# Optimization experiments

Measured on AMD Instinct MI355X. Metric: run time of the kernel, lower is better.

The kernel has to match this reference:

```python
import jax, jax.numpy as jnp
from jax import lax

D_MODEL = 1024
BATCH = 8
SEQ = 4096
DEPTH = 1

CTX_LEN = 256
GRID_W = 64
EPS = 1e-6
N_MOD = 6

A_WIDTH = D_MODEL
A_GROUPS = 8
A_GROUP_DIM = A_WIDTH // A_GROUPS
A_CHUNK = 128

B_HEADS = 4
B_DK = D_MODEL // 2 // B_HEADS
B_DV = D_MODEL // B_HEADS
B_QK_WIDTH = B_HEADS * B_DK
B_V_WIDTH = B_HEADS * B_DV
GATE_RANK = 16
GATE_TEMP = 16.0
GLA_CHUNK = 64

D_FF = ((8 * D_MODEL // 3 + 255) // 256) * 256

IN_SIZES = (A_WIDTH, A_WIDTH, B_QK_WIDTH, B_QK_WIDTH, B_V_WIDTH, B_V_WIDTH,
            GATE_RANK, GATE_RANK, D_MODEL, D_MODEL)


def _split_offsets():
    offs, acc = [], 0
    for s in IN_SIZES[:-1]:
        acc += s
        offs.append(acc)
    return offs


def _rmsnorm(x, g):
    xf = x.astype(jnp.float32)
    y = xf * lax.rsqrt(jnp.mean(xf * xf, axis=-1, keepdims=True) + EPS)
    return (y * g.astype(jnp.float32)).astype(x.dtype)


def _layernorm(x, g, b):
    xf = x.astype(jnp.float32)
    mu = jnp.mean(xf, axis=-1, keepdims=True)
    xc = xf - mu
    y = xc * lax.rsqrt(jnp.mean(xc * xc, axis=-1, keepdims=True) + EPS)
    return (y * g.astype(jnp.float32) + b.astype(jnp.float32)).astype(x.dtype)


def _modulate(xn, shift, scale):
    return xn * (1 + scale) + shift


def _chunk_mlp(u, v, n_chunks, ln_v_g, ln_v_b, w_spatial, b_spatial):
    B, T, _ = u.shape
    u = jax.nn.gelu(u, approximate=False)
    v = _layernorm(jax.nn.gelu(v, approximate=False), ln_v_g, ln_v_b)
    vc = v.reshape(B, n_chunks, A_CHUNK, A_GROUPS, A_GROUP_DIM)
    mixed = jnp.einsum('gpq,bnqgc->bnpgc', w_spatial, vc) + jnp.transpose(b_spatial)[:, :, None]
    return u * mixed.reshape(B, T, A_WIDTH)


def _gla_heads(q, k, v, af, ab, w_af, b_af, w_ab, b_ab):
    B, T, _ = q.shape
    f32 = jnp.float32
    q = q.astype(f32).reshape(B, T, B_HEADS, B_DK) * (B_DK ** -0.5)
    k = k.astype(f32).reshape(B, T, B_HEADS, B_DK)
    v = v.astype(f32).reshape(B, T, B_HEADS, B_DV)
    lf = (jax.nn.log_sigmoid((af @ w_af + b_af).astype(f32)) / GATE_TEMP).reshape(B, T, B_HEADS, B_DK)
    lb = (jax.nn.log_sigmoid((ab @ w_ab + b_ab).astype(f32)) / GATE_TEMP).reshape(B, T, B_HEADS, B_DK)
    return q, k, v, lf, lb


def _gla_scan(q, k, v, log_a, s0):
    B, T, H, DK = q.shape
    DV = v.shape[-1]
    n = T // GLA_CHUNK

    def to_chunks(t):
        return jnp.moveaxis(t.reshape(B, n, GLA_CHUNK, H, t.shape[-1]), 1, 0)

    mask = jnp.tril(jnp.ones((GLA_CHUNK, GLA_CHUNK), dtype=bool))

    def step(s, xs):
        qc, kc, vc, gc = xs
        b = jnp.cumsum(gc, axis=1)
        b_last = b[:, -1]
        q_dec = qc * jnp.exp(b)
        k_inv = kc * jnp.exp(-b)
        k_state = kc * jnp.exp(b_last[:, None] - b)
        o_inter = jnp.einsum('bchk,bhkv->bchv', q_dec, s)
        att = jnp.where(mask, jnp.einsum('bihk,bjhk->bhij', q_dec, k_inv), 0.0)
        o_intra = jnp.einsum('bhij,bjhv->bihv', att, vc)
        s_new = jnp.exp(b_last)[..., None] * s + jnp.einsum('bchk,bchv->bhkv', k_state, vc)
        return s_new, o_inter + o_intra

    s_fin, o = lax.scan(step, s0, (to_chunks(q), to_chunks(k), to_chunks(v), to_chunks(log_a)))
    o = jnp.moveaxis(o, 0, 1).reshape(B, T, H, DV)
    return o, s_fin


def _gla_out(o, r, gla_norm_g, dtype):
    B, T = o.shape[0], o.shape[1]
    o = o * lax.rsqrt(jnp.mean(o * o, axis=-1, keepdims=True) + EPS)
    o = o.reshape(B, T, B_V_WIDTH) * gla_norm_g.astype(jnp.float32)
    return o.astype(dtype) * jax.nn.silu(r)


def _token_mixer(h_lat, h_ctx, w_in, ln_v_g, ln_v_b, w_spatial, b_spatial,
                 w_alpha_f, b_alpha_f, w_alpha_b, b_alpha_b, gla_norm_g,
                 w_branch_a, w_branch_b, w_out, with_ctx_out):
    offs = _split_offsets()
    u_l, v_l, q_l, k_l, vv_l, r_l, af_l, ab_l, ga_l, gb_l = jnp.split(h_lat @ w_in, offs, axis=-1)
    u_c, v_c, q_c, k_c, vv_c, r_c, af_c, ab_c, ga_c, gb_c = jnp.split(h_ctx @ w_in, offs, axis=-1)
    B = h_lat.shape[0]

    ql, kl, vl, lfl, lbl = _gla_heads(q_l, k_l, vv_l, af_l, ab_l, w_alpha_f, b_alpha_f, w_alpha_b, b_alpha_b)
    qc, kc, vc, lfc, lbc = _gla_heads(q_c, k_c, vv_c, af_c, ab_c, w_alpha_f, b_alpha_f, w_alpha_b, b_alpha_b)
    s0 = jnp.zeros((B, B_HEADS, B_DK, B_DV), jnp.float32)
    fl = lambda t: jnp.flip(t, axis=1)
    o_cf, s_cf = _gla_scan(qc, kc, vc, lfc, s0)
    o_lf, _ = _gla_scan(ql, kl, vl, lfl, s_cf)
    o_cb, s_cb = _gla_scan(fl(qc), fl(kc), fl(vc), fl(lbc), s0)
    o_lb, _ = _gla_scan(fl(ql), fl(kl), fl(vl), fl(lbl), s_cb)
    b_lat = _gla_out(o_lf + fl(o_lb), r_l, gla_norm_g, h_lat.dtype)

    rows = h_lat.shape[1] // GRID_W
    a_lat = _chunk_mlp(u_l, v_l, rows // (A_CHUNK // GRID_W), ln_v_g, ln_v_b, w_spatial, b_spatial)

    def merge(a_out, b_out, ga, gb):
        y = jax.nn.sigmoid(ga) * (a_out @ w_branch_a) + jax.nn.sigmoid(gb) * (b_out @ w_branch_b)
        return y @ w_out

    out_lat = merge(a_lat, b_lat, ga_l, gb_l)
    if not with_ctx_out:
        return out_lat, None
    b_ctx = _gla_out(o_cf + fl(o_cb), r_c, gla_norm_g, h_ctx.dtype)
    a_ctx = _chunk_mlp(u_c, v_c, h_ctx.shape[1] // A_CHUNK, ln_v_g, ln_v_b, w_spatial, b_spatial)
    return out_lat, merge(a_ctx, b_ctx, ga_c, gb_c)


def _swiglu(h, w_ffn_in, w_ffn_out):
    a, g = jnp.split(h @ w_ffn_in, 2, axis=-1)
    return (jax.nn.silu(g) * a) @ w_ffn_out


def setup_inputs(seed: int = 0) -> dict:
    key = jax.random.key(seed)
    ks = jax.random.split(key, 24)
    f32 = jnp.float32
    nrm = lambda k, shape, s: jax.random.normal(k, shape, f32) * s
    L, D = DEPTH, D_MODEL
    return {
        "x": nrm(ks[0], (BATCH, SEQ, D), 1.0),
        "c": nrm(ks[1], (BATCH, D), 1.0),
        "ctx": nrm(ks[2], (BATCH, CTX_LEN, D), 1.0),
        "c_ctx": nrm(ks[3], (D,), 1.0),
        "w_ada": nrm(ks[4], (L, D, N_MOD * D), 0.5 * D ** -0.5),
        "b_ada": nrm(ks[5], (L, N_MOD * D), 0.02),
        "norm1_g": 1.0 + nrm(ks[6], (L, D), 0.02),
        "w_in": nrm(ks[7], (L, D, sum(IN_SIZES)), D ** -0.5),
        "ln_v_g": 1.0 + nrm(ks[8], (L, A_WIDTH), 0.02),
        "ln_v_b": nrm(ks[9], (L, A_WIDTH), 0.02),
        "w_spatial": nrm(ks[10], (L, A_GROUPS, A_CHUNK, A_CHUNK), A_CHUNK ** -0.5),
        "b_spatial": 1.0 + nrm(ks[11], (L, A_GROUPS, A_CHUNK), 0.02),
        "w_alpha_f": nrm(ks[12], (L, GATE_RANK, B_QK_WIDTH), GATE_RANK ** -0.5),
        "b_alpha_f": nrm(ks[13], (L, B_QK_WIDTH), 0.02),
        "w_alpha_b": nrm(ks[14], (L, GATE_RANK, B_QK_WIDTH), GATE_RANK ** -0.5),
        "b_alpha_b": nrm(ks[15], (L, B_QK_WIDTH), 0.02),
        "gla_norm_g": 1.0 + nrm(ks[16], (L, B_V_WIDTH), 0.02),
        "w_branch_a": nrm(ks[17], (L, A_WIDTH, D), A_WIDTH ** -0.5),
        "w_branch_b": nrm(ks[18], (L, B_V_WIDTH, D), B_V_WIDTH ** -0.5),
        "w_out": nrm(ks[19], (L, D, D), D ** -0.5),
        "norm2_g": 1.0 + nrm(ks[20], (L, D), 0.02),
        "w_ffn_in": nrm(ks[21], (L, D, 2 * D_FF), D ** -0.5),
        "w_ffn_out": nrm(ks[22], (L, D_FF, D), D_FF ** -0.5),
        "final_norm_g": 1.0 + nrm(ks[23], (D,), 0.02),
    }


def reference(x, c, ctx, c_ctx, w_ada, b_ada, norm1_g, w_in, ln_v_g, ln_v_b, w_spatial, b_spatial,
              w_alpha_f, b_alpha_f, w_alpha_b, b_alpha_b, gla_norm_g, w_branch_a, w_branch_b,
              w_out, norm2_g, w_ffn_in, w_ffn_out, final_norm_g):
    for l in range(DEPTH):
        update_ctx = l < DEPTH - 1
        mod = jnp.split((jax.nn.silu(c) @ w_ada[l] + b_ada[l])[:, None, :], N_MOD, axis=-1)
        mod_c = jnp.split(jax.nn.silu(c_ctx) @ w_ada[l] + b_ada[l], N_MOD, axis=-1)
        sh1, sc1, g1, sh2, sc2, g2 = mod
        sh1c, sc1c, g1c, sh2c, sc2c, g2c = mod_c

        h_lat = _modulate(_rmsnorm(x, norm1_g[l]), sh1, sc1)
        h_ctx = _modulate(_rmsnorm(ctx, norm1_g[l]), sh1c, sc1c)
        mix_l, mix_c = _token_mixer(h_lat, h_ctx, w_in[l], ln_v_g[l], ln_v_b[l], w_spatial[l], b_spatial[l],
                                    w_alpha_f[l], b_alpha_f[l], w_alpha_b[l], b_alpha_b[l], gla_norm_g[l],
                                    w_branch_a[l], w_branch_b[l], w_out[l], update_ctx)
        x = x + g1 * mix_l
        x = x + g2 * _swiglu(_modulate(_rmsnorm(x, norm2_g[l]), sh2, sc2), w_ffn_in[l], w_ffn_out[l])
        if update_ctx:
            ctx = ctx + g1c * mix_c
            ctx = ctx + g2c * _swiglu(_modulate(_rmsnorm(ctx, norm2_g[l]), sh2c, sc2c), w_ffn_in[l], w_ffn_out[l])
    return _rmsnorm(x, final_norm_g)
```

## Files before the change

### kernel.hip

```cpp
#include <hip/hip_runtime.h>
#include <stdint.h>
#include <cstdio>

typedef unsigned short bf16;
__device__ __forceinline__ float bf2f(bf16 v) { return __uint_as_float(((unsigned)v) << 16); }
__device__ __forceinline__ bf16 f2bf(float f) { unsigned u = __float_as_uint(f); u += 0x7fffu + ((u >> 16) & 1u); return (bf16)(u >> 16); }

constexpr int NB = 8, T = 4096, D = 1024, TC = 256;
constexpr int ML = NB * T;
constexpr int MC = NB * TC;
constexpr int M = ML + MC;
constexpr int NH = 4, DK = 128, DV = 256, QKW = 512, VW = 1024, RANK = 16;
constexpr int DFF = 2816, NIN = 7200;
constexpr float EPS = 1e-6f;
constexpr int C_U = 0, C_VA = 1024, C_Q = 2048, C_K = 2560, C_VV = 3072, C_R = 4096, C_AF = 5120, C_GA = 5152, C_GB = 6176;

constexpr size_t MiB = 1u << 20;
constexpr size_t WS_CTL = 0;
constexpr size_t WS_ROWSS = 256 * 1024, WS_ROWSS2 = 512 * 1024;
constexpr size_t WS_MOD = 1 * MiB;
constexpr size_t WS_CV = WS_MOD + 256 * 1024;
constexpr size_t WS_LNST = 2 * MiB;
constexpr size_t WS_GV2 = WS_MOD + 512 * 1024;
constexpr size_t WS_WSPF = 3 * MiB;
constexpr size_t WS_WT1A = 4 * MiB;
constexpr size_t WS_WTVV = WS_WT1A + 1280 * 1024 * 2;
constexpr size_t WS_WT1B = WS_WTVV + 2 * MiB;
constexpr size_t WS_WTVA = WS_WT1B + 8 * MiB;
constexpr size_t WS_WTA = WS_WTVA + 2 * MiB, WS_WTB = WS_WTA + 2 * MiB, WS_WTO = WS_WTB + 2 * MiB;
constexpr size_t WS_WTF1 = WS_WTO + 2 * MiB;
constexpr size_t WS_WTF2 = WS_WTF1 + 11 * MiB;
static_assert(WS_WTF2 + (size_t)1024 * 2816 * 2 <= 48 * MiB, "weights region");
constexpr size_t WS_H = 48 * MiB;
constexpr size_t WS_Q = 116 * MiB;
constexpr size_t WS_K = 148 * MiB;
constexpr size_t WS_AF = 182 * MiB;
constexpr size_t WS_VVT = 188 * MiB;
constexpr size_t WS_PKG = 256 * MiB;
constexpr size_t WS_OF = 423 * MiB;
constexpr size_t WS_OB = 116 * MiB;
constexpr size_t WS_U = 188 * MiB;
constexpr size_t WS_GVT = 256 * MiB;
constexpr size_t WS_R = 320 * MiB;
constexpr size_t WS_Y1 = 256 * MiB;
constexpr size_t WS_Y = 48 * MiB;
constexpr size_t WS_X1 = 384 * MiB;
constexpr size_t WS_A2 = 116 * MiB;
constexpr size_t WS_HB = 180 * MiB;
constexpr size_t WS_END = 512 * MiB;

__global__ void nv_transpose(const float* __restrict__ W, int K, int ldw, int col0, int ncols, bf16* __restrict__ WT) {
    __shared__ float tile[32][33];
    const int k0 = blockIdx.y * 32, n0 = blockIdx.x * 32, tx = threadIdx.x & 31, ty = threadIdx.x >> 5;
    for (int i = ty; i < 32; i += 8) tile[i][tx] = W[(size_t)(k0 + i) * ldw + col0 + n0 + tx];
    __syncthreads();
    for (int i = ty; i < 32; i += 8) WT[(size_t)(n0 + i) * K + k0 + tx] = f2bf(tile[tx][i]);
}
__global__ void nv_zero_bf16(bf16* p, size_t n) { for (size_t i = (size_t)blockIdx.x * blockDim.x + threadIdx.x; i < n; i += (size_t)gridDim.x * blockDim.x) p[i] = 0; }

__global__ void nv_ada(const float* __restrict__ c, const float* __restrict__ cctx, const float* __restrict__ w_ada, const float* __restrict__ b_ada, float* __restrict__ MOD) {
    __shared__ float s[9][1024];
    for (int i = threadIdx.x; i < 9 * 1024; i += blockDim.x) { const int r = i >> 10, k = i & 1023; const float v = r < 8 ? c[r * 1024 + k] : cctx[k]; s[r][k] = v / (1.f + expf(-v)); }
    __syncthreads();
    const int n = blockIdx.x * blockDim.x + threadIdx.x;
    float acc[9];
    for (int r = 0; r < 9; ++r) acc[r] = 0.f;
    for (int k = 0; k < 1024; ++k) { const float w = w_ada[(size_t)k * 6144 + n];
#pragma unroll
        for (int r = 0; r < 9; ++r) acc[r] += s[r][k] * w; }
    for (int r = 0; r < 9; ++r) MOD[r * 6144 + n] = acc[r] + b_ada[n];
}

__device__ __forceinline__ float wave_sum(float v) {
#pragma unroll
    for (int o = 1; o < 64; o <<= 1) v += __shfl_xor(v, o);
    return v;
}
__global__ void nv_modnorm(const float* __restrict__ xl, const float* __restrict__ xc, const float* __restrict__ g, const float* __restrict__ MOD, int shoff, int scoff, bf16* __restrict__ out, int nrows, int pad_) {
    const int row = blockIdx.x * (blockDim.x >> 6) + (threadIdx.x >> 6), lane = threadIdx.x & 63;
    if (row >= nrows) return;
    const float* xr = row < ML ? xl + (size_t)row * D : xc + (size_t)(row - ML) * D;
    const int mr = row < ML ? row / T : 8;
    float v[16]; float ss = 0.f;
#pragma unroll
    for (int j = 0; j < 16; ++j) { v[j] = xr[lane + 64 * j]; ss += v[j] * v[j]; }
    const float rstd = rsqrtf(wave_sum(ss) * (1.f / D) + EPS);
#pragma unroll
    for (int j = 0; j < 16; ++j) { const int cidx = lane + 64 * j; const float y = v[j] * rstd * g[cidx];
        out[(size_t)row * D + cidx] = f2bf(y * (1.f + MOD[mr * 6144 + scoff + cidx]) + MOD[mr * 6144 + shoff + cidx]); }
}

template <class Epi, bool DUAL>
__global__ void __launch_bounds__(256) nv_gemm(const bf16* __restrict__ A, const bf16* __restrict__ Bt, int Mrows, int N, int K, int pad_, Epi epi) {
    __shared__ float As[32][65], Bs[32][65], Bs2[DUAL ? 32 : 1][65];
    const int tid = threadIdx.x, tx = tid & 15, ty = tid >> 4;
    const int m0 = blockIdx.y * 64, n0 = blockIdx.x * 64;
    float acc[4][4], acc2[4][4];
#pragma unroll
    for (int i = 0; i < 4; ++i)
#pragma unroll
        for (int j = 0; j < 4; ++j) { acc[i][j] = 0.f; acc2[i][j] = 0.f; }
    const int lr = tid >> 2, lk = (tid & 3) * 8;
    const int am = m0 + lr, bn = n0 + lr < N ? n0 + lr : N - 1;
    const bf16* ap = A + (size_t)am * K + lk;
    const bf16* bp = Bt + (size_t)epi.brow(bn) * K + lk;
    const bf16* bp2 = DUAL ? Bt + (size_t)epi.brow2(bn) * K + lk : bp;
    for (int k0 = 0; k0 < K; k0 += 32) {
        const uint4 av = *(const uint4*)(ap + k0), bv = *(const uint4*)(bp + k0);
        const unsigned aw[4] = {av.x, av.y, av.z, av.w}, bw[4] = {bv.x, bv.y, bv.z, bv.w};
#pragma unroll
        for (int j = 0; j < 4; ++j) { As[lk + 2 * j][lr] = __uint_as_float(aw[j] << 16); As[lk + 2 * j + 1][lr] = __uint_as_float(aw[j] & 0xffff0000u);
                                      Bs[lk + 2 * j][lr] = __uint_as_float(bw[j] << 16); Bs[lk + 2 * j + 1][lr] = __uint_as_float(bw[j] & 0xffff0000u); }
        if (DUAL) { const uint4 cv = *(const uint4*)(bp2 + k0); const unsigned cw[4] = {cv.x, cv.y, cv.z, cv.w};
#pragma unroll
            for (int j = 0; j < 4; ++j) { Bs2[lk + 2 * j][lr] = __uint_as_float(cw[j] << 16); Bs2[lk + 2 * j + 1][lr] = __uint_as_float(cw[j] & 0xffff0000u); } }
        __syncthreads();
#pragma unroll 8
        for (int k = 0; k < 32; ++k) {
            float a[4], b[4], b2[4];
#pragma unroll
            for (int i = 0; i < 4; ++i) { a[i] = As[k][ty * 4 + i]; b[i] = Bs[k][tx * 4 + i]; b2[i] = DUAL ? Bs2[k][tx * 4 + i] : 0.f; }
#pragma unroll
            for (int i = 0; i < 4; ++i)
#pragma unroll
                for (int j = 0; j < 4; ++j) { acc[i][j] += a[i] * b[j]; if (DUAL) acc2[i][j] += a[i] * b2[j]; }
        }
        __syncthreads();
    }
#pragma unroll
    for (int i = 0; i < 4; ++i)
#pragma unroll
        for (int j = 0; j < 4; ++j) { const int m = m0 + ty * 4 + i, n = n0 + tx * 4 + j; if (m < Mrows && n < N) epi(m, n, acc[i][j], acc2[i][j]); }
}
__device__ __forceinline__ float gelu_erf(float v) { return 0.5f * v * (1.f + erff(v * 0.70710678118654752f)); }
__device__ __forceinline__ float sigmoidf_(float v) { return 1.f / (1.f + expf(-v)); }
struct EpBase { __device__ int brow(int n) const { return n; } __device__ int brow2(int n) const { return n; } };
struct EpQ : EpBase { bf16* O; int ld; float sc; __device__ void operator()(int m, int n, float a, float) const { O[(size_t)m * ld + n] = f2bf(a * sc); } };
struct EpF32 : EpBase { float* O; int ld; int pad; __device__ void operator()(int m, int n, float a, float) const { O[(size_t)m * ld + n] = a; } };
struct EpT : EpBase { bf16* O; int ld; int act; __device__ void operator()(int m, int n, float a, float) const { O[(size_t)n * ld + m] = f2bf(act ? gelu_erf(a) : a); } };
struct EpAct : EpBase { bf16* O; int ld; int act; __device__ void operator()(int m, int n, float a, float) const { float v = act == 1 ? gelu_erf(a) : act == 2 ? a * sigmoidf_(a) : sigmoidf_(a); O[(size_t)m * ld + n] = f2bf(v); } };
struct EpY1 : EpBase { const bf16* G; float* Y1; __device__ void operator()(int m, int n, float a, float) const { Y1[(size_t)m * D + n] = bf2f(G[(size_t)m * D + n]) * a; } };
struct EpY : EpBase { const bf16* G; const float* Y1; bf16* Y; __device__ void operator()(int m, int n, float a, float) const { Y[(size_t)m * D + n] = f2bf(Y1[(size_t)m * D + n] + bf2f(G[(size_t)m * D + n]) * a); } };
struct EpRes : EpBase { const float* X; const float* MOD; float* O; int goff; int pad; __device__ void operator()(int m, int n, float a, float) const { O[(size_t)m * D + n] = X[(size_t)m * D + n] + MOD[(m / T) * 6144 + goff + n] * a; } };
struct EpSwi { bf16* O; __device__ int brow(int n) const { return 256 * (n >> 7) + (n & 127); } __device__ int brow2(int n) const { return 256 * (n >> 7) + 128 + (n & 127); }
    __device__ void operator()(int m, int n, float a, float g) const { O[(size_t)m * DFF + n] = f2bf(a * (g * sigmoidf_(g))); } };

__global__ void __launch_bounds__(256) nv_gla(const bf16* __restrict__ Q, const bf16* __restrict__ Kb, const float* __restrict__ AF, const bf16* __restrict__ VVT,
                                              const float* __restrict__ w_af, const float* __restrict__ b_af, const float* __restrict__ w_ab, const float* __restrict__ b_ab,
                                              bf16* __restrict__ OF, bf16* __restrict__ OB) {
    const int dir = blockIdx.x & 1, h = (blockIdx.x >> 1) & 3, b = blockIdx.x >> 3, tid = threadIdx.x;
    __shared__ float sa[128], sk[128], sq[128], wl[16][128], bl[128];
    const float* wsrc = dir ? w_ab : w_af; const float* bsrc = dir ? b_ab : b_af;
    for (int i = tid; i < 16 * 128; i += 256) wl[i >> 7][i & 127] = wsrc[(i >> 7) * QKW + h * DK + (i & 127)];
    if (tid < 128) bl[tid] = bsrc[h * DK + tid];
    float S[128];
#pragma unroll
    for (int i = 0; i < 128; ++i) S[i] = 0.f;
    bf16* O = dir ? OB : OF;
    const bf16* vrow = VVT + (size_t)(h * DV + tid) * M;
    __syncthreads();
    for (int step = 0; step < TC + T; ++step) {
        const bool isctx = step < TC;
        int row;
        if (isctx) row = ML + b * TC + (dir ? TC - 1 - step : step);
        else { const int t = step - TC; row = b * T + (dir ? T - 1 - t : t); }
        if (tid < 128) {
            float z = bl[tid];
#pragma unroll
            for (int r = 0; r < 16; ++r) z += AF[(size_t)row * 32 + dir * 16 + r] * wl[r][tid];
            const float ls = fminf(z, 0.f) - log1pf(expf(-fabsf(z)));
            sa[tid] = expf(ls * (1.f / 16.f));
            sk[tid] = bf2f(Kb[(size_t)row * QKW + h * DK + tid]);
            sq[tid] = isctx ? 0.f : bf2f(Q[(size_t)row * QKW + h * DK + tid]);
        }
        const float v = bf2f(vrow[row]);
        __syncthreads();
        float o = 0.f;
#pragma unroll
        for (int i = 0; i < 128; ++i) { S[i] = sa[i] * S[i] + sk[i] * v; o += sq[i] * S[i]; }
        if (!isctx) O[(size_t)row * VW + h * DV + tid] = f2bf(o);
        __syncthreads();
    }
}

__global__ void nv_lnstat(const bf16* __restrict__ GVT, float* __restrict__ ST) {
    const int t = blockIdx.x * blockDim.x + threadIdx.x;
    float s = 0.f, s2 = 0.f;
    for (int c = 0; c < 1024; ++c) { const float v = bf2f(GVT[(size_t)c * ML + t]); s += v; }
    const float mean = s * (1.f / 1024.f);
    for (int c = 0; c < 1024; ++c) { const float d = bf2f(GVT[(size_t)c * ML + t]) - mean; s2 += d * d; }
    ST[2 * t] = mean; ST[2 * t + 1] = rsqrtf(s2 * (1.f / 1024.f) + EPS);
}
__global__ void __launch_bounds__(256) nv_chunkmlp(bf16* __restrict__ U, const bf16* __restrict__ GVT, const float* __restrict__ ST, const float* __restrict__ lng, const float* __restrict__ lnb,
                                                   const float* __restrict__ wsp, const float* __restrict__ bsp) {
    extern __shared__ float vt[];
    const int ch = blockIdx.x, g = blockIdx.y, tok0 = ch * 128, tid = threadIdx.x;
    for (int i = tid; i < 128 * 128; i += 256) { const int c = i >> 7, q = i & 127; const int cc = g * 128 + c;
        const float v = bf2f(GVT[(size_t)cc * ML + tok0 + q]);
        vt[q * 128 + c] = (v - ST[2 * (tok0 + q)]) * ST[2 * (tok0 + q) + 1] * lng[cc] + lnb[cc]; }
    __syncthreads();
    const int c = tid & 127;
    for (int p = tid >> 7; p < 128; p += 2) {
        float acc = 0.f;
        const float* wr = wsp + ((size_t)g * 128 + p) * 128;
        for (int q = 0; q < 128; ++q) acc += wr[q] * vt[q * 128 + c];
        acc += bsp[g * 128 + p];
        const size_t o = (size_t)(tok0 + p) * D + g * 128 + c;
        U[o] = f2bf(bf2f(U[o]) * acc);
    }
}
__global__ void nv_glaout(bf16* __restrict__ OF, const bf16* __restrict__ OB, const bf16* __restrict__ R, const float* __restrict__ gain) {
    const int w = blockIdx.x * (blockDim.x >> 6) + (threadIdx.x >> 6), lane = threadIdx.x & 63;
    const int row = w >> 2, h = w & 3;
    float v[4]; float ss = 0.f;
#pragma unroll
    for (int j = 0; j < 4; ++j) { const size_t o = (size_t)row * VW + h * DV + lane + 64 * j; v[j] = bf2f(OF[o]) + bf2f(OB[o]); ss += v[j] * v[j]; }
    const float rstd = rsqrtf(wave_sum(ss) * (1.f / DV) + EPS);
#pragma unroll
    for (int j = 0; j < 4; ++j) { const int cidx = h * DV + lane + 64 * j; const size_t o = (size_t)row * VW + cidx; OF[o] = f2bf(v[j] * rstd * gain[cidx] * bf2f(R[o])); }
}
__global__ void nv_finalnorm(float* __restrict__ X, const float* __restrict__ g) {
    const int row = blockIdx.x * (blockDim.x >> 6) + (threadIdx.x >> 6), lane = threadIdx.x & 63;
    float v[16]; float ss = 0.f;
#pragma unroll
    for (int j = 0; j < 16; ++j) { v[j] = X[(size_t)row * D + lane + 64 * j]; ss += v[j] * v[j]; }
    const float rstd = rsqrtf(wave_sum(ss) * (1.f / D) + EPS);
#pragma unroll
    for (int j = 0; j < 16; ++j) X[(size_t)row * D + lane + 64 * j] = v[j] * rstd * g[lane + 64 * j];
}


namespace pg8 {
#define PG8_LAS __attribute__((address_space(3)))
typedef unsigned short bf16_t;
typedef short bf16x8 __attribute__((ext_vector_type(8)));
typedef float f32x4 __attribute__((ext_vector_type(4)));
typedef float f32x2 __attribute__((ext_vector_type(2)));
typedef unsigned u32x4 __attribute__((ext_vector_type(4)));
constexpr int BM = 256, BK = 64, HALF = 128, HTB = HALF * BK * 2, STAGE_BYTES = 8 * HTB;
__host__ __device__ __forceinline__ int lds_byte(int r, int c) { const int st = (r >> 4) * 2 + (c >> 5), rr = r & 15, cc = c & 31, ob = rr * 64 + cc * 2; return st * 1024 + (ob ^ (((ob >> 9) & 1) << 5)); }
__host__ __device__ __forceinline__ void stage_rc(int b, int& R, int& C) { const int st = b / 1024, sb = b % 1024, swz = sb ^ (((sb >> 9) & 1) << 5); R = (st >> 1) * 16 + swz / 64; C = (st & 1) * 32 + (swz % 64) / 2; }
__host__ __device__ __forceinline__ int perm32(int rho) { const int n = rho >> 4, i = rho & 15; return 8 * (i >> 2) + 4 * n + (i & 3); }
struct Unit { const char* pA; const char* pB; char* pO; int ldc, act, aux, pm, pn; };
__device__ __forceinline__ unsigned cvt_pk_bf16(float lo, float hi) { typedef __bf16 v2bf __attribute__((ext_vector_type(2))); typedef float v2f __attribute__((ext_vector_type(2)));
    const v2f x = {lo, hi}; const v2bf y = __builtin_convertvector(x, v2bf); return __builtin_bit_cast(unsigned, y); }
__device__ __forceinline__ f32x2 gelu_pk(f32x2 v) {
    const f32x2 av = __builtin_elementwise_abs(v), d = av * 0.2316418882f + 1.0f;
    f32x2 t; t.x = __builtin_amdgcn_rcpf(d.x); t.y = __builtin_amdgcn_rcpf(d.y);
    f32x2 q = t * 0.5307027145f + (-0.7265760135f); q = q * t + 0.7107068705f; q = q * t + (-0.142248368f); q = q * t + 0.127414796f; q = q * t;
    const f32x2 s = (v * v) * (-0.72134752044f);
    f32x2 e; e.x = __builtin_amdgcn_exp2f(s.x); e.y = __builtin_amdgcn_exp2f(s.y);
    const f32x2 m = v * (q * e), r = v - m;
    f32x2 o; o.x = v.x < 0.f ? m.x : r.x; o.y = v.y < 0.f ? m.y : r.y; return o;
}
__device__ __forceinline__ float sigm(float x) { return __builtin_amdgcn_rcpf(1.0f + __builtin_amdgcn_exp2f(x * -1.44269504089f)); }
__device__ __forceinline__ int xcd_remap(int L, int nwg) { const int q = nwg / 8, r = nwg % 8, xcd = L % 8, off = L / 8; return (xcd < r ? xcd * (q + 1) : r * (q + 1) + (xcd - r) * q) + off; }

template <class Epi, class Sched, bool ALIGN_EPI, bool SP2>
__device__ __forceinline__ void gemm_phase(PG8_LAS unsigned char* lds, const int K, const Sched& S, const Epi& E) {
    const int tid = threadIdx.x, wid = __builtin_amdgcn_readfirstlane(tid >> 6), lane = tid & 63, wr = wid >> 2, wc = wid & 3, fr = lane & 15, fq = lane >> 4;
    const int nt = K / BK;
    unsigned voffA[2], voffB[2];
#pragma unroll
    for (int i = 0; i < 2; ++i) { int R, C; stage_rc(tid * 16 + i * 8192, R, C); const int Rb = (R & ~31) + perm32(R & 31);
        voffA[i] = (unsigned)(R * K + C) * 2u; voffB[i] = (unsigned)(Rb * K + C) * 2u; }
    const size_t kstep = (size_t)(BK * 2);
    const size_t hstep = (size_t)HALF * K * 2;
    const unsigned ldsw = (unsigned)wid * 1024u;
    const int aoff = lds_byte(wr * 64 + fr, fq * 8), boff = lds_byte(wc * 32 + fr, fq * 8);
#define PG8_SA(b, h) (((b) * 2 + (h)) * HTB)
#define PG8_SB(b, h) ((4 + (b) * 2 + (h)) * HTB)
#define PG8_STAGE(bufoff, gbase, voff) do { _Pragma("unroll") for (int _i = 0; _i < 2; ++_i) \
        __builtin_amdgcn_global_load_lds((const unsigned*)((const char*)(gbase) + (voff)[_i]), (PG8_LAS unsigned*)(lds + (bufoff) + ldsw + _i * 8192), 16, 0, 0); } while (0)
#define PG8_LDA(dst, b, h) do { _Pragma("unroll") for (int m = 0; m < 4; ++m) _Pragma("unroll") for (int k = 0; k < 2; ++k) dst[m][k] = *(const PG8_LAS bf16x8*)(lds + PG8_SA(b, h) + aoff + m * 2048 + k * 1024); } while (0)
#define PG8_LDB(dst, b, h) do { _Pragma("unroll") for (int n = 0; n < 2; ++n) _Pragma("unroll") for (int k = 0; k < 2; ++k) dst[n][k] = *(const PG8_LAS bf16x8*)(lds + PG8_SB(b, h) + boff + n * 2048 + k * 1024); } while (0)
#define PG8_MMA(ai, bj, At, Bt) do { __builtin_amdgcn_s_setprio(1); _Pragma("unroll") for (int m = 0; m < 4; ++m) _Pragma("unroll") for (int n = 0; n < 2; ++n) _Pragma("unroll") for (int k = 0; k < 2; ++k) \
        acc[ai][bj][m][n] = __builtin_amdgcn_mfma_f32_16x16x32_bf16(Bt[n][k], At[m][k], acc[ai][bj][m][n], 0, 0, 0); __builtin_amdgcn_s_setprio(0); } while (0)
#define PG8_WAIT_V(n) asm volatile("s_waitcnt vmcnt(" #n ")" ::: "memory")
#define PG8_WAIT_L(n) asm volatile("s_waitcnt lgkmcnt(" #n ")" ::: "memory")
#define PG8_BAR __builtin_amdgcn_s_barrier()
#define PG8_SCHED __builtin_amdgcn_sched_barrier(0)
    Unit cur, nxt; int ui = 0;
    if (!S.next(0, cur)) return;
    f32x4 acc[2][2][4][2];
#pragma unroll
    for (int a = 0; a < 2; ++a)
#pragma unroll
        for (int b = 0; b < 2; ++b)
#pragma unroll
            for (int m = 0; m < 4; ++m)
#pragma unroll
                for (int n = 0; n < 2; ++n) acc[a][b][m][n] = (f32x4){0.f, 0.f, 0.f, 0.f};
    bf16x8 At[4][2], B0[2][2], B1[2][2];
    const char* cA = cur.pA; const char* cB = cur.pB;
    if constexpr (SP2) {
        PG8_STAGE(PG8_SB(0, 0), cB, voffB); PG8_STAGE(PG8_SB(0, 1), cB + hstep, voffB); PG8_STAGE(PG8_SA(0, 0), cA, voffA); PG8_STAGE(PG8_SA(0, 1), cA + hstep, voffA);
        if (wr == 1) PG8_BAR;
        PG8_WAIT_V(2); PG8_BAR;
        PG8_STAGE(PG8_SB(1, 0), cB + kstep, voffB); PG8_STAGE(PG8_SA(1, 0), cA + kstep, voffA); PG8_STAGE(PG8_SB(1, 1), cB + hstep + kstep, voffB);
        PG8_WAIT_V(6); PG8_BAR;
    } else {
        PG8_STAGE(PG8_SB(0, 0), cB, voffB); PG8_STAGE(PG8_SA(0, 0), cA, voffA); PG8_STAGE(PG8_SB(0, 1), cB + hstep, voffB); PG8_STAGE(PG8_SA(0, 1), cA + hstep, voffA);
        if (wr == 1) PG8_BAR;
        PG8_WAIT_V(4); PG8_BAR;
        PG8_STAGE(PG8_SB(1, 0), cB + kstep, voffB); PG8_STAGE(PG8_SA(1, 0), cA + kstep, voffA); PG8_STAGE(PG8_SB(1, 1), cB + hstep + kstep, voffB);
        PG8_WAIT_V(6); PG8_BAR;
    }
    for (;;) {
        const bool has_next = S.next(ui + 1, nxt);
        const char* nA = has_next ? nxt.pA : cA; const char* nB = has_next ? nxt.pB : cB;
        for (int t = 0; t < nt; t += 2) {
            const bool last = (t == nt - 2);
            const char* a1 = cA + (size_t)(t + 1) * kstep;
            const char* a2 = last ? nA : cA + (size_t)(t + 2) * kstep; const char* b2 = last ? nB : cB + (size_t)(t + 2) * kstep;
            const char* a3 = a2 + kstep; const char* b3 = b2 + kstep;
            if constexpr (SP2) {
            PG8_LDB(B0, 0, 0); PG8_LDB(B1, 0, 1); PG8_SCHED; PG8_LDA(At, 0, 0); PG8_STAGE(PG8_SA(1, 1), a1 + hstep, voffA);
            PG8_WAIT_V(8); PG8_WAIT_L(0); PG8_BAR; PG8_MMA(0, 0, At, B0); PG8_MMA(0, 1, At, B1); PG8_BAR; PG8_SCHED;
            PG8_LDA(At, 0, 1); PG8_STAGE(PG8_SB(0, 0), b2, voffB); PG8_STAGE(PG8_SB(0, 1), b2 + hstep, voffB); PG8_STAGE(PG8_SA(0, 0), a2, voffA);
            PG8_WAIT_V(8); PG8_WAIT_L(0); PG8_BAR; PG8_MMA(1, 0, At, B0); PG8_MMA(1, 1, At, B1); PG8_BAR; PG8_SCHED;
            PG8_LDB(B0, 1, 0); PG8_LDB(B1, 1, 1); PG8_SCHED; PG8_LDA(At, 1, 0); PG8_STAGE(PG8_SA(0, 1), a2 + hstep, voffA);
            PG8_WAIT_V(8); PG8_WAIT_L(0); PG8_BAR; PG8_MMA(0, 0, At, B0); PG8_MMA(0, 1, At, B1); PG8_BAR; PG8_SCHED;
            PG8_LDA(At, 1, 1); PG8_STAGE(PG8_SB(1, 0), b3, voffB); PG8_STAGE(PG8_SB(1, 1), b3 + hstep, voffB); PG8_STAGE(PG8_SA(1, 0), a3, voffA);
            PG8_WAIT_V(8); PG8_WAIT_L(0); PG8_BAR; PG8_MMA(1, 0, At, B0); PG8_MMA(1, 1, At, B1); PG8_BAR; PG8_SCHED;
            } else {
            PG8_LDB(B0, 0, 0); PG8_SCHED; PG8_LDA(At, 0, 0); PG8_STAGE(PG8_SA(1, 1), a1 + hstep, voffA);
            PG8_WAIT_L(8); PG8_BAR; PG8_WAIT_L(0); PG8_MMA(0, 0, At, B0); PG8_BAR; PG8_SCHED;
            PG8_LDB(B1, 0, 1); PG8_STAGE(PG8_SB(0, 0), b2, voffB);
            PG8_BAR; PG8_WAIT_L(0); PG8_MMA(0, 1, At, B1); PG8_BAR;
            PG8_LDA(At, 0, 1); PG8_STAGE(PG8_SA(0, 0), a2, voffA);
            PG8_BAR; PG8_WAIT_L(0); PG8_MMA(1, 0, At, B0); PG8_BAR; PG8_SCHED;
            PG8_STAGE(PG8_SB(0, 1), b2 + hstep, voffB);
            PG8_WAIT_V(6); PG8_BAR; PG8_MMA(1, 1, At, B1); PG8_BAR;
            PG8_LDB(B0, 1, 0); PG8_SCHED; PG8_LDA(At, 1, 0); PG8_STAGE(PG8_SA(0, 1), a2 + hstep, voffA);
            PG8_WAIT_L(8); PG8_BAR; PG8_WAIT_L(0); PG8_MMA(0, 0, At, B0); PG8_BAR; PG8_SCHED;
            PG8_LDB(B1, 1, 1); PG8_STAGE(PG8_SB(1, 0), b3, voffB);
            PG8_BAR; PG8_WAIT_L(0); PG8_MMA(0, 1, At, B1); PG8_BAR;
            PG8_LDA(At, 1, 1); PG8_STAGE(PG8_SA(1, 0), a3, voffA);
            PG8_BAR; PG8_WAIT_L(0); PG8_MMA(1, 0, At, B0); PG8_BAR; PG8_SCHED;
            PG8_STAGE(PG8_SB(1, 1), b3 + hstep, voffB);
            PG8_WAIT_V(6); PG8_BAR; PG8_MMA(1, 1, At, B1); PG8_BAR;
            }
        }
        if constexpr (ALIGN_EPI) { if (wr == 0) PG8_BAR; }
        E(acc, cur, wr, wc, fr, fq);
        if (!has_next) break;
#pragma unroll
        for (int a = 0; a < 2; ++a)
#pragma unroll
            for (int b = 0; b < 2; ++b)
#pragma unroll
                for (int m = 0; m < 4; ++m)
#pragma unroll
                    for (int n = 0; n < 2; ++n) acc[a][b][m][n] = (f32x4){0.f, 0.f, 0.f, 0.f};
        cur = nxt; cA = nA; cB = nB; ++ui;
        if constexpr (ALIGN_EPI) { if (wr == 1) PG8_BAR; }
    }
    PG8_WAIT_V(0);
    if constexpr (!ALIGN_EPI) { if (wr == 0) PG8_BAR; }
    PG8_BAR;
#undef PG8_SA
#undef PG8_SB
#undef PG8_STAGE
#undef PG8_LDA
#undef PG8_LDB
#undef PG8_MMA
#undef PG8_WAIT_V
#undef PG8_WAIT_L
#undef PG8_BAR
#undef PG8_SCHED
}

enum Act { ACT_NONE = 0, ACT_GELU = 1, ACT_SILU = 2, ACT_SIGM = 3, ACT_QSC = 4, ACT_AF32 = 5 };
struct EpiAct {
    template <int ACT> __device__ __forceinline__ void run(const f32x4 (&acc)[2][2][4][2], const Unit& u, int r0, int c0) const {
        bf16_t* O = (bf16_t*)u.pO;
#pragma unroll
        for (int ai = 0; ai < 2; ++ai)
#pragma unroll
            for (int m = 0; m < 4; ++m) { bf16_t* rowp = O + (size_t)(r0 + ai * HALF + m * 16) * u.ldc + c0;
#pragma unroll
                for (int bj = 0; bj < 2; ++bj) { f32x4 v0 = acc[ai][bj][m][0], v1 = acc[ai][bj][m][1];
                    if (ACT == ACT_GELU) { f32x2 a = gelu_pk((f32x2){v0[0], v0[1]}), b = gelu_pk((f32x2){v0[2], v0[3]}), c = gelu_pk((f32x2){v1[0], v1[1]}), d = gelu_pk((f32x2){v1[2], v1[3]});
                        v0 = (f32x4){a.x, a.y, b.x, b.y}; v1 = (f32x4){c.x, c.y, d.x, d.y}; }
                    if (ACT == ACT_SILU) {
#pragma unroll
                        for (int j = 0; j < 4; ++j) { v0[j] = v0[j] * sigm(v0[j]); v1[j] = v1[j] * sigm(v1[j]); } }
                    if (ACT == ACT_SIGM) {
#pragma unroll
                        for (int j = 0; j < 4; ++j) { v0[j] = sigm(v0[j]); v1[j] = sigm(v1[j]); } }
                    if (ACT == ACT_QSC) { v0 = v0 * 0.08838834764831845f; v1 = v1 * 0.08838834764831845f; }
                    u32x4 w; w.x = cvt_pk_bf16(v0[0], v0[1]); w.y = cvt_pk_bf16(v0[2], v0[3]); w.z = cvt_pk_bf16(v1[0], v1[1]); w.w = cvt_pk_bf16(v1[2], v1[3]);
                    *(u32x4*)(rowp + bj * HALF) = w; } }
    }
    __device__ __forceinline__ void operator()(const f32x4 (&acc)[2][2][4][2], const Unit& u, int wr, int wc, int fr, int fq) const {
        const int r0 = wr * 64 + fr, c0 = wc * 32 + 8 * fq;
        switch (u.act) {
        case ACT_NONE: run<ACT_NONE>(acc, u, r0, c0); break;
        case ACT_GELU: run<ACT_GELU>(acc, u, r0, c0); break;
        case ACT_SILU: run<ACT_SILU>(acc, u, r0, c0); break;
        case ACT_SIGM: run<ACT_SIGM>(acc, u, r0, c0); break;
        case ACT_QSC:  run<ACT_QSC>(acc, u, r0, c0); break;
        default:
            if (wc == 0) { float* O = (float*)u.pO;
#pragma unroll
                for (int ai = 0; ai < 2; ++ai)
#pragma unroll
                    for (int m = 0; m < 4; ++m) { float* rowp = O + (size_t)(r0 + ai * HALF + m * 16) * u.ldc + 8 * fq;
                        *(f32x4*)rowp = acc[ai][0][m][0]; *(f32x4*)(rowp + 4) = acc[ai][0][m][1]; } }
            break;
        }
    }
};
struct EpiY1 { const bf16_t* G; float* Y1;
    __device__ __forceinline__ void operator()(const f32x4 (&acc)[2][2][4][2], const Unit& u, int wr, int wc, int fr, int fq) const {
        const size_t o0 = (size_t)(u.pm * BM + wr * 64 + fr) * 1024 + u.pn * BM + wc * 32 + 8 * fq;
#pragma unroll
        for (int ai = 0; ai < 2; ++ai)
#pragma unroll
            for (int m = 0; m < 4; ++m)
#pragma unroll
                for (int bj = 0; bj < 2; ++bj) { const size_t o = o0 + (size_t)(ai * HALF + m * 16) * 1024 + bj * HALF;
                    const u32x4 g = *(const u32x4*)(G + o);
                    f32x4 v0 = acc[ai][bj][m][0], v1 = acc[ai][bj][m][1];
                    v0[0] *= __uint_as_float(g.x << 16); v0[1] *= __uint_as_float(g.x & 0xffff0000u); v0[2] *= __uint_as_float(g.y << 16); v0[3] *= __uint_as_float(g.y & 0xffff0000u);
                    v1[0] *= __uint_as_float(g.z << 16); v1[1] *= __uint_as_float(g.z & 0xffff0000u); v1[2] *= __uint_as_float(g.w << 16); v1[3] *= __uint_as_float(g.w & 0xffff0000u);
                    *(f32x4*)(Y1 + o) = v0; *(f32x4*)(Y1 + o + 4) = v1; }
    }
};
struct EpiY { const bf16_t* G; const float* Y1; bf16_t* Y;
    __device__ __forceinline__ void operator()(const f32x4 (&acc)[2][2][4][2], const Unit& u, int wr, int wc, int fr, int fq) const {
        const size_t o0 = (size_t)(u.pm * BM + wr * 64 + fr) * 1024 + u.pn * BM + wc * 32 + 8 * fq;
#pragma unroll
        for (int ai = 0; ai < 2; ++ai)
#pragma unroll
            for (int m = 0; m < 4; ++m)
#pragma unroll
                for (int bj = 0; bj < 2; ++bj) { const size_t o = o0 + (size_t)(ai * HALF + m * 16) * 1024 + bj * HALF;
                    const u32x4 g = *(const u32x4*)(G + o); const f32x4 y0 = *(const f32x4*)(Y1 + o), y1 = *(const f32x4*)(Y1 + o + 4);
                    f32x4 v0 = acc[ai][bj][m][0], v1 = acc[ai][bj][m][1];
                    v0[0] = y0[0] + v0[0] * __uint_as_float(g.x << 16); v0[1] = y0[1] + v0[1] * __uint_as_float(g.x & 0xffff0000u); v0[2] = y0[2] + v0[2] * __uint_as_float(g.y << 16); v0[3] = y0[3] + v0[3] * __uint_as_float(g.y & 0xffff0000u);
                    v1[0] = y1[0] + v1[0] * __uint_as_float(g.z << 16); v1[1] = y1[1] + v1[1] * __uint_as_float(g.z & 0xffff0000u); v1[2] = y1[2] + v1[2] * __uint_as_float(g.w << 16); v1[3] = y1[3] + v1[3] * __uint_as_float(g.w & 0xffff0000u);
                    u32x4 w; w.x = cvt_pk_bf16(v0[0], v0[1]); w.y = cvt_pk_bf16(v0[2], v0[3]); w.z = cvt_pk_bf16(v1[0], v1[1]); w.w = cvt_pk_bf16(v1[2], v1[3]);
                    *(u32x4*)(Y + o) = w; }
    }
};
struct EpiRes { const float* X; const float* MOD; float* O; int goff;
    __device__ __forceinline__ void operator()(const f32x4 (&acc)[2][2][4][2], const Unit& u, int wr, int wc, int fr, int fq) const {
        const int cb = u.pn * BM + wc * 32 + 8 * fq; const size_t o0 = (size_t)(u.pm * BM + wr * 64 + fr) * 1024 + cb;
        const float* gp = MOD + ((u.pm * BM) / T) * 6144 + goff + cb;
        f32x4 g[2][2];
#pragma unroll
        for (int bj = 0; bj < 2; ++bj) { g[bj][0] = *(const f32x4*)(gp + bj * HALF); g[bj][1] = *(const f32x4*)(gp + bj * HALF + 4); }
#pragma unroll
        for (int ai = 0; ai < 2; ++ai)
#pragma unroll
            for (int m = 0; m < 4; ++m)
#pragma unroll
                for (int bj = 0; bj < 2; ++bj) { const size_t o = o0 + (size_t)(ai * HALF + m * 16) * 1024 + bj * HALF;
                    const f32x4 x0 = *(const f32x4*)(X + o), x1 = *(const f32x4*)(X + o + 4);
                    *(f32x4*)(O + o) = x0 + g[bj][0] * acc[ai][bj][m][0]; *(f32x4*)(O + o + 4) = x1 + g[bj][1] * acc[ai][bj][m][1]; }
    }
};
struct EpiSwi { bf16_t* HBp;
    __device__ __forceinline__ void operator()(const f32x4 (&acc)[2][2][4][2], const Unit& u, int wr, int wc, int fr, int fq) const {
        const size_t o0 = (size_t)(u.pm * BM + wr * 64 + fr) * DFF + u.pn * HALF + wc * 32 + 8 * fq;
#pragma unroll
        for (int ai = 0; ai < 2; ++ai)
#pragma unroll
            for (int m = 0; m < 4; ++m) { const f32x4 a0 = acc[ai][0][m][0], a1 = acc[ai][0][m][1], g0 = acc[ai][1][m][0], g1 = acc[ai][1][m][1]; f32x4 v0, v1;
#pragma unroll
                for (int j = 0; j < 4; ++j) { v0[j] = a0[j] * g0[j] * sigm(g0[j]); v1[j] = a1[j] * g1[j] * sigm(g1[j]); }
                u32x4 w; w.x = cvt_pk_bf16(v0[0], v0[1]); w.y = cvt_pk_bf16(v0[2], v0[3]); w.z = cvt_pk_bf16(v1[0], v1[1]); w.w = cvt_pk_bf16(v1[2], v1[3]);
                *(u32x4*)(HBp + o0 + (size_t)(ai * HALF + m * 16) * DFF) = w; }
    }
};

struct EpiRes2 { const float* X; const float* MOD; const float* GV2; float* X1; bf16_t* A2; unsigned long long* ROWSS;
    __device__ __forceinline__ void operator()(const f32x4 (&acc)[2][2][4][2], const Unit& u, int wr, int wc, int fr, int fq) const {
        const int cb = u.pn * BM + wc * 32 + 8 * fq, bidx = (u.pm * BM) / T; const int r0 = u.pm * BM + wr * 64 + fr; const size_t o0 = (size_t)r0 * 1024 + cb;
        const float* gp = MOD + bidx * 6144 + 2048 + cb; const float* vp = GV2 + bidx * 1024 + cb;
        f32x4 g[2][2], gv[2][2];
#pragma unroll
        for (int bj = 0; bj < 2; ++bj) { g[bj][0] = *(const f32x4*)(gp + bj * HALF); g[bj][1] = *(const f32x4*)(gp + bj * HALF + 4); gv[bj][0] = *(const f32x4*)(vp + bj * HALF); gv[bj][1] = *(const f32x4*)(vp + bj * HALF + 4); }
#pragma unroll
        for (int ai = 0; ai < 2; ++ai)
#pragma unroll
            for (int m = 0; m < 4; ++m) { float ss = 0.f;
#pragma unroll
                for (int bj = 0; bj < 2; ++bj) { const size_t o = o0 + (size_t)(ai * HALF + m * 16) * 1024 + bj * HALF;
                    const f32x4 x0 = *(const f32x4*)(X + o) + g[bj][0] * acc[ai][bj][m][0], x1 = *(const f32x4*)(X + o + 4) + g[bj][1] * acc[ai][bj][m][1];
                    *(f32x4*)(X1 + o) = x0; *(f32x4*)(X1 + o + 4) = x1;
                    ss += (x0[0] * x0[0] + x0[1] * x0[1]) + (x0[2] * x0[2] + x0[3] * x0[3]) + (x1[0] * x1[0] + x1[1] * x1[1]) + (x1[2] * x1[2] + x1[3] * x1[3]);
                    const f32x4 a0 = x0 * gv[bj][0], a1 = x1 * gv[bj][1];
                    u32x4 w; w.x = cvt_pk_bf16(a0[0], a0[1]); w.y = cvt_pk_bf16(a0[2], a0[3]); w.z = cvt_pk_bf16(a1[0], a1[1]); w.w = cvt_pk_bf16(a1[2], a1[3]);
                    *(u32x4*)(A2 + o) = w; }
                ss += __shfl_xor(ss, 16); ss += __shfl_xor(ss, 32);
                if (fq == 0) atomicAdd(ROWSS + r0 + ai * HALF + m * 16, (unsigned long long)(ss * 1073741824.0f)); }
    }
};
struct EpiSwi2 { bf16_t* HBp; const unsigned long long* ROWSS; const float* CV;
    __device__ __forceinline__ void operator()(const f32x4 (&acc)[2][2][4][2], const Unit& u, int wr, int wc, int fr, int fq) const {
        const int r0 = u.pm * BM + wr * 64 + fr, cc = u.pn * HALF + wc * 32 + 8 * fq, bidx = (u.pm * BM) / T;
        const size_t o0 = (size_t)r0 * DFF + cc;
        const float* cp = CV + bidx * (2 * DFF) + cc;
        const f32x4 ca0 = *(const f32x4*)cp, ca1 = *(const f32x4*)(cp + 4), cg0 = *(const f32x4*)(cp + DFF), cg1 = *(const f32x4*)(cp + DFF + 4);
#pragma unroll
        for (int ai = 0; ai < 2; ++ai)
#pragma unroll
            for (int m = 0; m < 4; ++m) { const float rs = __builtin_amdgcn_rsqf((float)ROWSS[r0 + ai * HALF + m * 16] * (1.0f / (1073741824.0f * 1024.0f)) + EPS);
                const f32x4 a0 = acc[ai][0][m][0] * rs + ca0, a1 = acc[ai][0][m][1] * rs + ca1, g0 = acc[ai][1][m][0] * rs + cg0, g1 = acc[ai][1][m][1] * rs + cg1; f32x4 v0, v1;
#pragma unroll
                for (int j = 0; j < 4; ++j) { v0[j] = a0[j] * g0[j] * sigm(g0[j]); v1[j] = a1[j] * g1[j] * sigm(g1[j]); }
                u32x4 w; w.x = cvt_pk_bf16(v0[0], v0[1]); w.y = cvt_pk_bf16(v0[2], v0[3]); w.z = cvt_pk_bf16(v1[0], v1[1]); w.w = cvt_pk_bf16(v1[2], v1[3]);
                *(u32x4*)(HBp + o0 + (size_t)(ai * HALF + m * 16) * DFF) = w; }
    }
};
struct OrderGrid { const char* A; const char* Bt; int nM, nN, K, G, c;
    __device__ __forceinline__ bool next(int i, Unit& u) const {
        const int nwg = nM * nN; const long L = (long)i * G + c; if (L >= nwg) return false;
        const int w = xcd_remap((int)L, nwg);
        const int nig = 8 * nN, gid = w / nig, fm = gid * 8, gsz = (nM - fm) < 8 ? (nM - fm) : 8;
        u.pm = fm + ((w % nig) % gsz); u.pn = (w % nig) / gsz;
        u.pA = A + (size_t)u.pm * 256 * K * 2; u.pB = Bt + (size_t)u.pn * 256 * K * 2; u.pO = nullptr; u.ldc = 0; u.act = 0; u.aux = 0; return true;
    }
};
struct Order1A { const char* H; const char* WT1A; const char* WTVV; char* Q; char* Kb; char* AFp; char* VVT; int G, c;
    __device__ __forceinline__ bool next(int i, Unit& u) const {
        constexpr int NWG = 1208; const long L = (long)i * G + c; if (L >= NWG) return false;
        int w = xcd_remap((int)L, NWG);
        int tok, col; bool swapped;
        if (w < 640) { const int gid = w / 40, r = w % 40; tok = gid * 8 + (r & 7); col = r >> 3; swapped = false; }
        else if (w < 1152) { w -= 640; const int gid = w / 32, r = w & 31; tok = gid * 8 + (r & 7); col = r >> 3; swapped = true; }
        else if (w < 1176) { w -= 1152; tok = 128 + (w & 7); col = 2 + (w >> 3); swapped = false; }
        else { w -= 1176; tok = 128 + (w & 7); col = w >> 3; swapped = true; }
        u.pm = tok; u.pn = col; u.aux = 0;
        const char* hp = H + (size_t)tok * 256 * 1024 * 2;
        if (swapped) { u.pA = WTVV + (size_t)col * 256 * 1024 * 2; u.pB = hp; u.pO = VVT + ((size_t)(col * 256) * M + tok * 256) * 2; u.ldc = M; u.act = ACT_NONE; }
        else { u.pA = hp; u.pB = WT1A + (size_t)col * 256 * 1024 * 2;
            if (col < 2) { u.pO = Q + ((size_t)(tok * 256) * QKW + col * 256) * 2; u.ldc = QKW; u.act = ACT_QSC; }
            else if (col < 4) { u.pO = Kb + ((size_t)(tok * 256) * QKW + (col - 2) * 256) * 2; u.ldc = QKW; u.act = ACT_NONE; }
            else { u.pO = AFp + (size_t)(tok * 256) * 32 * 4; u.ldc = 32; u.act = ACT_AF32; } }
        return true;
    }
};
struct Order1B { const char* H; const char* WT1B; const char* WTVA; char* U; char* R; char* GA; char* GB; char* GVT; int G, c;
    __device__ __forceinline__ bool next(int i, Unit& u) const {
        constexpr int NWG = 2560; const long L = (long)i * G + c; if (L >= NWG) return false;
        int w = xcd_remap((int)L, NWG);
        u.aux = 0;
        if (w < 2048) { const int gid = w >> 7, r = w & 127, tok = gid * 8 + (r & 7), col = r >> 3; u.pm = tok; u.pn = col;
            u.pA = H + (size_t)tok * 256 * 1024 * 2; u.pB = WT1B + (size_t)col * 256 * 1024 * 2; u.ldc = 1024;
            const int seg = col >> 2; const long long dR = R - U, dGA = GA - U, dGB = GB - U;
            const long long dsel = (seg == 1 ? dR : 0ll) + (seg == 2 ? dGA : 0ll) + (seg == 3 ? dGB : 0ll);
            u.act = seg == 0 ? ACT_GELU : seg == 1 ? ACT_SILU : ACT_SIGM;
            u.pO = U + dsel + ((size_t)(tok * 256) * 1024 + (col & 3) * 256) * 2; }
        else { w -= 2048; const int gid = w >> 5, r = w & 31, tok = gid * 8 + (r & 7), ch = r >> 3; u.pm = tok; u.pn = ch;
            u.pA = WTVA + (size_t)ch * 256 * 1024 * 2; u.pB = H + (size_t)tok * 256 * 1024 * 2; u.pO = GVT + ((size_t)(ch * 256) * ML + tok * 256) * 2; u.ldc = ML; u.act = ACT_GELU; }
        return true;
    }
};
}

#define LAS __attribute__((address_space(3)))

namespace gla {
typedef short bf16x8 __attribute__((ext_vector_type(8)));
typedef float f32x4 __attribute__((ext_vector_type(4)));
typedef unsigned u32x4 __attribute__((ext_vector_type(4)));
typedef unsigned u32x2 __attribute__((ext_vector_type(2)));
constexpr int PKG_L_BYTES = 41984, PKG_C_BYTES = 17408, OFF_EL = 0, OFF_KS = 1024, OFF_QD = 17408, OFF_AT = 33792;
constexpr size_t WS_PKGC = 487 * MiB;
static_assert(WS_PKG + (size_t)64 * 64 * PKG_L_BYTES <= WS_OF && WS_PKGC + (size_t)64 * 4 * PKG_C_BYTES <= WS_END, "package regions");
constexpr float LOG2E = 1.44269504088896f;
__device__ __forceinline__ unsigned cvt_pk(float lo, float hi) { typedef __bf16 v2bf __attribute__((ext_vector_type(2))); typedef float v2f __attribute__((ext_vector_type(2)));
    const v2f x = {lo, hi}; const v2bf y = __builtin_convertvector(x, v2bf); return __builtin_bit_cast(unsigned, y); }
__device__ __forceinline__ float bfr(float f) { return __uint_as_float((__float_as_uint(f) + 0x7fffu + ((__float_as_uint(f) >> 16) & 1u)) & 0xffff0000u); }
__device__ __forceinline__ char* pkg_ptr(unsigned char* ws, int seq, int ch) {
    return ch < 4 ? (char*)ws + WS_PKGC + (size_t)(seq * 4 + ch) * PKG_C_BYTES : (char*)ws + WS_PKG + (size_t)(seq * 64 + (ch - 4)) * PKG_L_BYTES;
}
#define GLA_BAR() do { asm volatile("s_waitcnt lgkmcnt(0)" ::: "memory"); __builtin_amdgcn_s_barrier(); asm volatile("" ::: "memory"); } while (0)

__device__ __forceinline__ void prepass_phase(LAS unsigned char* lds, unsigned char* ws, const float* w_af, const float* b_af, const float* w_ab, const float* b_ab, int G, int c) {
    const int tid = threadIdx.x, w = __builtin_amdgcn_readfirstlane(tid >> 6), lane = tid & 63, lc = lane & 15, lg = lane >> 4;
    LAS float* B2 = (LAS float*)lds;
    LAS float* BL = (LAS float*)(lds + 33792);
    LAS unsigned char* QD = lds + 34816;
    LAS unsigned char* KI = lds + 51200;
    LAS unsigned short* KST = (LAS unsigned short*)(lds + 67584);
    const bf16* Qg = (const bf16*)(ws + WS_Q); const bf16* Kg = (const bf16*)(ws + WS_K); const float* AF = (const float*)(ws + WS_AF);
    for (int item = c; item < 64 * 68; item += G) {
        const int seq = item / 68, ch = item - seq * 68, dir = seq >> 5, b = (seq >> 2) & 7, h = seq & 3;
        const bool isctx = ch < 4;
        const int row0 = isctx ? ML + b * TC + ch * 64 : b * T + (ch - 4) * 64;
        char* pk = pkg_ptr(ws, seq, ch);
        {
            const int dk = 16 * w + lc;
            const float* wsrc = (dir ? w_ab : w_af) + h * DK + dk;
            bf16x8 bh, bl;
#pragma unroll
            for (int j = 0; j < 8; ++j) { const float wv = wsrc[((8 * lg + j) & 15) * QKW]; const float hi = bfr(wv); const float lo = bfr(wv - hi);
                bh[j] = (short)(__float_as_uint(hi) >> 16); bl[j] = lg < 2 ? (short)(__float_as_uint(lo) >> 16) : (short)0; }
            const float bias = (dir ? b_ab : b_af)[h * DK + dk];
            float g2[4][4];
#pragma unroll
            for (int tt = 0; tt < 4; ++tt) {
                const float* ap = AF + (size_t)(row0 + 16 * tt + lc) * 32 + dir * 16 + 8 * (lg & 1);
                const f32x4 a0 = *(const f32x4*)ap, a1 = *(const f32x4*)(ap + 4);
                bf16x8 af;
#pragma unroll
                for (int j = 0; j < 8; ++j) { const float v = j < 4 ? a0[j] : a1[j - 4]; const float hi = bfr(v); const float lo = bfr(v - hi); af[j] = (short)(__float_as_uint(lg < 2 ? hi : lo) >> 16); }
                f32x4 z = (f32x4){0.f, 0.f, 0.f, 0.f};
                z = __builtin_amdgcn_mfma_f32_16x16x32_bf16(af, bh, z, 0, 0, 0);
                z = __builtin_amdgcn_mfma_f32_16x16x32_bf16(af, bl, z, 0, 0, 0);
#pragma unroll
                for (int r = 0; r < 4; ++r) { const float zz = z[r] + bias;
                    const float ls2 = fminf(zz, 0.f) * LOG2E - __builtin_amdgcn_logf(1.0f + __builtin_amdgcn_exp2f(-fabsf(zz) * LOG2E));
                    g2[tt][r] = ls2 * (1.0f / 16.0f); }
            }
            float pre[4][4], tot[4], all[4][4];
#pragma unroll
            for (int tt = 0; tt < 4; ++tt) { pre[tt][0] = g2[tt][0]; pre[tt][1] = pre[tt][0] + g2[tt][1]; pre[tt][2] = pre[tt][1] + g2[tt][2]; pre[tt][3] = pre[tt][2] + g2[tt][3]; tot[tt] = pre[tt][3]; }
#pragma unroll
            for (int tt = 0; tt < 4; ++tt)
#pragma unroll
                for (int q = 0; q < 4; ++q) all[tt][q] = __shfl(tot[tt], lc + 16 * q);
            float run = 0.f, total;
            float offs[4];
#pragma unroll
            for (int tt = 0; tt < 4; ++tt) { offs[tt] = run + (lg > 0 ? all[tt][0] : 0.f) + (lg > 1 ? all[tt][1] : 0.f) + (lg > 2 ? all[tt][2] : 0.f); run += (all[tt][0] + all[tt][1]) + (all[tt][2] + all[tt][3]); }
            total = run;
#pragma unroll
            for (int tt = 0; tt < 4; ++tt)
#pragma unroll
                for (int r = 0; r < 4; ++r) { const float incl = offs[tt] + pre[tt][r]; const float bb = dir ? (total - incl) + g2[tt][r] : incl; B2[(16 * tt + 4 * lg + r) * 132 + dk] = bb; }
            if (lg == 0) { BL[dk] = total; ((float*)(pk + OFF_EL))[dk] = __builtin_amdgcn_exp2f(total); }
        }
        GLA_BAR();
#pragma unroll
        for (int rep = 0; rep < 2; ++rep) {
            const int f = w + 8 * rep, it = f >> 2, s = f & 3, i = 16 * it + lc, d0 = 32 * s + 4 * lg, d1 = d0 + 16;
            const f32x4 b0 = *(const LAS f32x4*)(B2 + i * 132 + d0), b1 = *(const LAS f32x4*)(B2 + i * 132 + d1), l0 = *(const LAS f32x4*)(BL + d0), l1 = *(const LAS f32x4*)(BL + d1);
            const size_t ro = (size_t)(row0 + i) * QKW + h * DK;
            const u32x2 k0 = *(const u32x2*)(Kg + ro + d0), k1 = *(const u32x2*)(Kg + ro + d1);
            float kv[8] = {__uint_as_float(k0.x << 16), __uint_as_float(k0.x & 0xffff0000u), __uint_as_float(k0.y << 16), __uint_as_float(k0.y & 0xffff0000u),
                           __uint_as_float(k1.x << 16), __uint_as_float(k1.x & 0xffff0000u), __uint_as_float(k1.y << 16), __uint_as_float(k1.y & 0xffff0000u)};
            float bb[8] = {b0[0], b0[1], b0[2], b0[3], b1[0], b1[1], b1[2], b1[3]}, ll[8] = {l0[0], l0[1], l0[2], l0[3], l1[0], l1[1], l1[2], l1[3]};
#pragma unroll
            for (int e = 0; e < 8; ++e) { const int dk = (e < 4 ? d0 : d1) + (e & 3); KST[dk * 64 + i] = (unsigned short)(__float_as_uint(bfr(kv[e] * __builtin_amdgcn_exp2f(ll[e] - bb[e]))) >> 16); }
            if (!isctx) {
                const u32x2 q0 = *(const u32x2*)(Qg + ro + d0), q1 = *(const u32x2*)(Qg + ro + d1);
                float qv[8] = {__uint_as_float(q0.x << 16), __uint_as_float(q0.x & 0xffff0000u), __uint_as_float(q0.y << 16), __uint_as_float(q0.y & 0xffff0000u),
                               __uint_as_float(q1.x << 16), __uint_as_float(q1.x & 0xffff0000u), __uint_as_float(q1.y << 16), __uint_as_float(q1.y & 0xffff0000u)};
                float qd[8], ki[8];
#pragma unroll
                for (int e = 0; e < 8; ++e) { qd[e] = qv[e] * __builtin_amdgcn_exp2f(bb[e]); ki[e] = kv[e] * __builtin_amdgcn_exp2f(-bb[e]); }
                u32x4 qw, kw; qw.x = cvt_pk(qd[0], qd[1]); qw.y = cvt_pk(qd[2], qd[3]); qw.z = cvt_pk(qd[4], qd[5]); qw.w = cvt_pk(qd[6], qd[7]);
                kw.x = cvt_pk(ki[0], ki[1]); kw.y = cvt_pk(ki[2], ki[3]); kw.z = cvt_pk(ki[4], ki[5]); kw.w = cvt_pk(ki[6], ki[7]);
                *(LAS u32x4*)(QD + f * 1024 + lane * 16) = qw; *(LAS u32x4*)(KI + f * 1024 + lane * 16) = kw;
                *(u32x4*)(pk + OFF_QD + f * 1024 + lane * 16) = qw;
            }
        }
        GLA_BAR();
        if (!isctx) {
            const int s2 = w >> 2, it = w & 3;
            f32x4 d0v = (f32x4){0.f, 0.f, 0.f, 0.f}, d1v = (f32x4){0.f, 0.f, 0.f, 0.f};
#pragma unroll
            for (int s = 0; s < 4; ++s) { const bf16x8 qf = *(const LAS bf16x8*)(QD + (it * 4 + s) * 1024 + lane * 16);
                const bf16x8 ka = *(const LAS bf16x8*)(KI + ((2 * s2) * 4 + s) * 1024 + lane * 16), kb = *(const LAS bf16x8*)(KI + ((2 * s2 + 1) * 4 + s) * 1024 + lane * 16);
                d0v = __builtin_amdgcn_mfma_f32_16x16x32_bf16(ka, qf, d0v, 0, 0, 0); d1v = __builtin_amdgcn_mfma_f32_16x16x32_bf16(kb, qf, d1v, 0, 0, 0); }
            const int i = 16 * it + lc; float a[8];
#pragma unroll
            for (int e = 0; e < 8; ++e) { const int j = 32 * s2 + (e < 4 ? 0 : 16) + 4 * lg + (e & 3); const float v = e < 4 ? d0v[e] : d1v[e - 4]; a[e] = (dir ? (i <= j) : (i >= j)) ? v : 0.f; }
            u32x4 aw; aw.x = cvt_pk(a[0], a[1]); aw.y = cvt_pk(a[2], a[3]); aw.z = cvt_pk(a[4], a[5]); aw.w = cvt_pk(a[6], a[7]);
            *(u32x4*)(pk + OFF_AT + (it * 2 + s2) * 1024 + lane * 16) = aw;
        }
#pragma unroll
        for (int rep = 0; rep < 2; ++rep) { const int fi = 2 * w + rep, dkt = fi >> 1, sp = fi & 1, dk = 16 * dkt + lc;
            const u32x2 x0 = *(const LAS u32x2*)(KST + dk * 64 + 32 * sp + 4 * lg), x1 = *(const LAS u32x2*)(KST + dk * 64 + 32 * sp + 16 + 4 * lg);
            u32x4 o; o.x = x0.x; o.y = x0.y; o.z = x1.x; o.w = x1.y;
            *(u32x4*)(pk + OFF_KS + fi * 1024 + lane * 16) = o; }
    }
}

__device__ __forceinline__ void scan_phase(LAS unsigned char* lds, unsigned char* ws, int G, int c) {
    const int tid = threadIdx.x, w = __builtin_amdgcn_readfirstlane(tid >> 6), lane = tid & 63, lc = lane & 15, lg = lane >> 4;
    const bf16* VVT = (const bf16*)(ws + WS_VVT);
    const int vc = (G % 8 == 0) ? (c % 8) * (G / 8) + c / 8 : c;
    for (int item = vc; item < 256; item += G) {
        const int seq = item >> 2, vs = item & 3, dir = seq >> 5, b = (seq >> 2) & 7, h = seq & 3;
        bf16* O = (bf16*)(ws + (dir ? WS_OB : WS_OF));
        auto chunk_of = [&](int st) { return st < 4 ? (dir ? 3 - st : st) : 4 + (dir ? 63 - (st - 4) : st - 4); };
        if (w >= 4) {
            const int lw = w - 4;
            auto issue = [&](int st) { const int ch = chunk_of(st); const char* pk = pkg_ptr(ws, seq, ch); LAS unsigned char* dst = lds + (st % 3) * PKG_L_BYTES;
                const int np = ch < 4 ? 4 : 10;
                for (int p = 0; p < np; ++p) { const int piece = lw + 4 * p; __builtin_amdgcn_global_load_lds((const unsigned*)(pk + piece * 1024 + lane * 16), (LAS unsigned*)(dst + piece * 1024), 16, 0, 0); }
                const int piece = ch < 4 ? 16 : 40; __builtin_amdgcn_global_load_lds((const unsigned*)(pk + piece * 1024 + lane * 16), (LAS unsigned*)(dst + piece * 1024), 16, 0, 0); };
            issue(0); issue(1);
            for (int st = 0; st < 68; ++st) {
                if (st + 1 < 68) { if (chunk_of(st + 1) < 4) asm volatile("s_waitcnt vmcnt(5)" ::: "memory"); else asm volatile("s_waitcnt vmcnt(11)" ::: "memory"); }
                else asm volatile("s_waitcnt vmcnt(0)" ::: "memory");
                __builtin_amdgcn_s_barrier();
                if (st + 2 < 68) issue(st + 2);
            }
            __builtin_amdgcn_s_barrier();
        } else {
            const int dvb = vs * 64 + 16 * w;
            const bf16* vrow = VVT + (size_t)(h * DV + dvb + lc) * M;
            f32x4 S[8];
#pragma unroll
            for (int t = 0; t < 8; ++t) S[t] = (f32x4){0.f, 0.f, 0.f, 0.f};
            auto row_of = [&](int st) { const int ch = chunk_of(st); return ch < 4 ? ML + b * TC + ch * 64 : b * T + (ch - 4) * 64; };
            auto load_v = [&](int st, bf16x8 (&vf)[2]) { const bf16* p = vrow + row_of(st);
#pragma unroll
                for (int sp = 0; sp < 2; ++sp) { const u32x2 x0 = *(const u32x2*)(p + 32 * sp + 4 * lg), x1 = *(const u32x2*)(p + 32 * sp + 16 + 4 * lg);
                    u32x4 t; t.x = x0.x; t.y = x0.y; t.z = x1.x; t.w = x1.y; vf[sp] = __builtin_bit_cast(bf16x8, t); } };
            bf16x8 vf[2], vn[2];
            load_v(0, vf);
            for (int st = 0; st < 68; ++st) {
                if (st + 1 < 68) load_v(st + 1, vn);
                GLA_BAR();
                const LAS unsigned char* base = lds + (st % 3) * PKG_L_BYTES;
                const int ch = chunk_of(st);
                if (ch >= 4) {
                    bf16x8 sa[4];
#pragma unroll
                    for (int s = 0; s < 4; ++s) { u32x4 t; t.x = cvt_pk(S[2 * s][0], S[2 * s][1]); t.y = cvt_pk(S[2 * s][2], S[2 * s][3]); t.z = cvt_pk(S[2 * s + 1][0], S[2 * s + 1][1]); t.w = cvt_pk(S[2 * s + 1][2], S[2 * s + 1][3]); sa[s] = __builtin_bit_cast(bf16x8, t); }
                    const int row0 = b * T + (ch - 4) * 64;
#pragma unroll
                    for (int it = 0; it < 4; ++it) { f32x4 o = (f32x4){0.f, 0.f, 0.f, 0.f};
#pragma unroll
                        for (int s = 0; s < 4; ++s) { const bf16x8 qf = *(const LAS bf16x8*)(base + OFF_QD + (it * 4 + s) * 1024 + lane * 16); o = __builtin_amdgcn_mfma_f32_16x16x32_bf16(sa[s], qf, o, 0, 0, 0); }
#pragma unroll
                        for (int s2 = 0; s2 < 2; ++s2) { const bf16x8 af = *(const LAS bf16x8*)(base + OFF_AT + (it * 2 + s2) * 1024 + lane * 16); o = __builtin_amdgcn_mfma_f32_16x16x32_bf16(vf[s2], af, o, 0, 0, 0); }
                        u32x2 ow; ow.x = cvt_pk(o[0], o[1]); ow.y = cvt_pk(o[2], o[3]);
                        *(u32x2*)(O + (size_t)(row0 + 16 * it + lc) * VW + h * DV + dvb + 4 * lg) = ow; }
                }
#pragma unroll
                for (int t = 0; t < 8; ++t) { const f32x4 el = *(const LAS f32x4*)(base + OFF_EL + (16 * t + 4 * lg) * 4); S[t] = S[t] * el;
#pragma unroll
                    for (int sp = 0; sp < 2; ++sp) { const bf16x8 kf = *(const LAS bf16x8*)(base + OFF_KS + (t * 2 + sp) * 1024 + lane * 16); S[t] = __builtin_amdgcn_mfma_f32_16x16x32_bf16(kf, vf[sp], S[t], 0, 0, 0); } }
                vf[0] = vn[0]; vf[1] = vn[1];
            }
            GLA_BAR();
        }
    }
}
}


#define XB_TMO      128
#define XB_XCNT(j)  (256  + 64 * (j))
#define XB_XSUB(j)  (1280 + 64 * (j))
#define XB_XGEN(j)  (2304 + 64 * (j))
#define XB_TOP      3328
#define XB_TOPGEN   3392
#define XCD_BAR_WORDS 3456
#define XB_SPIN_CAP (1u << 18)
__device__ __forceinline__ unsigned xb_ld(unsigned* p)              { return __hip_atomic_load(p, __ATOMIC_RELAXED, __HIP_MEMORY_SCOPE_AGENT); }
__device__ __forceinline__ unsigned xb_add(unsigned* p, unsigned v) { return __hip_atomic_fetch_add(p, v, __ATOMIC_RELAXED, __HIP_MEMORY_SCOPE_AGENT); }
__device__ __forceinline__ unsigned xb_xcc_id() { return (unsigned)__builtin_amdgcn_s_getreg((3 << 11) | 20) & 0xFu; }
#define XB_SPIN(cond, bar) do { unsigned _sp = 0; while (cond) { __builtin_amdgcn_s_sleep(1); \
    if ((++_sp & 255u) == 0u) { if (xb_ld(&(bar)[XB_TMO])) break; if (_sp > XB_SPIN_CAP) { atomicAdd(&(bar)[XB_TMO], 1u); break; } } } } while (0)
struct XcdBarrier { unsigned* bar; unsigned x; volatile LAS unsigned* st; };
__device__ __forceinline__ XcdBarrier xcd_barrier_post(unsigned* bar, volatile LAS unsigned* st) {
    XcdBarrier b; b.bar = bar; b.x = xb_xcc_id(); b.st = st;
    if (threadIdx.x == 0) (void)xb_add(&bar[XB_XCNT(b.x)], 1u);
    return b;
}
__device__ __forceinline__ void xcd_barrier_complete(unsigned* bar, unsigned x, unsigned& nloc, unsigned& nx) {
    const unsigned G = gridDim.x * gridDim.y * gridDim.z;
    unsigned sum, cnt, mine, sp = 0u;
    for (;;) {
        sum = 0u; cnt = 0u; mine = 0u;
#pragma unroll
        for (unsigned j = 0; j < 16; ++j) { const unsigned c = xb_ld(&bar[XB_XCNT(j)]); sum += c; cnt += (c > 0u) ? 1u : 0u; mine = (j == x) ? c : mine; }
        if (sum == G) break;
        __builtin_amdgcn_s_sleep(1);
        if ((++sp & 255u) == 0u) { if (xb_ld(&bar[XB_TMO])) break; if (sp > XB_SPIN_CAP) { atomicAdd(&bar[XB_TMO], 1u); break; } }
    }
    nloc = mine > 0u ? mine : 1u; nx = cnt > 0u ? cnt : 1u;
}
__device__ __forceinline__ void xcd_barrier(const XcdBarrier& b) {
    asm volatile("s_waitcnt vmcnt(0)" ::: "memory");
    __syncthreads();
    if (threadIdx.x == 0) {
        unsigned* bar = b.bar;
        __builtin_amdgcn_s_waitcnt(0);
        unsigned nloc = b.st[0], nx = b.st[1];
        if (nloc == 0u) { xcd_barrier_complete(bar, b.x, nloc, nx); b.st[0] = nloc; b.st[1] = nx; }
        const unsigned old = xb_add(&bar[XB_XSUB(b.x)], 1u);
        const unsigned gen = old / nloc;
        if (old + 1u == (gen + 1u) * nloc) {
            __builtin_amdgcn_fence(__ATOMIC_RELEASE, "agent");
            asm volatile("s_waitcnt vmcnt(0)" ::: "memory");
            const unsigned og = xb_add(&bar[XB_TOP], 1u);
            const unsigned tg = og / nx;
            if (og + 1u == (tg + 1u) * nx) xb_add(&bar[XB_TOPGEN], 1u);
            else XB_SPIN(xb_ld(&bar[XB_TOPGEN]) == tg, bar);
            __builtin_amdgcn_fence(__ATOMIC_ACQUIRE, "agent");
            xb_add(&bar[XB_XGEN(b.x)], 1u);
            asm volatile("s_waitcnt vmcnt(0)" ::: "memory");
        } else {
            XB_SPIN(xb_ld(&bar[XB_XGEN(b.x)]) == gen, bar);
            __builtin_amdgcn_fence(__ATOMIC_ACQUIRE, "agent");
            asm volatile("s_waitcnt vmcnt(0)" ::: "memory");
        }
    }
    __syncthreads();
}

namespace thin {
typedef float f32x4 __attribute__((ext_vector_type(4)));
typedef unsigned u32x4 __attribute__((ext_vector_type(4)));
typedef unsigned u32x2 __attribute__((ext_vector_type(2)));
typedef short bf16x8 __attribute__((ext_vector_type(8)));
using gla::cvt_pk;
__device__ __forceinline__ float lo16(unsigned w) { return __uint_as_float(w << 16); }
__device__ __forceinline__ float hi16(unsigned w) { return __uint_as_float(w & 0xffff0000u); }
__device__ __forceinline__ void tr_item(const float* W, int K, int ldw, int col0, bf16* WT, int mode, LAS float* scr, int item, int nblk, int lane) {
    const int kb = item / nblk, nb = item % nblk, k0 = 64 * kb, n0 = 32 * nb;
#pragma unroll 8
    for (int i = 0; i < 32; ++i) { const int kk = 2 * i + (lane >> 5); scr[kk * 33 + (lane & 31)] = W[(size_t)(k0 + kk) * ldw + col0 + n0 + (lane & 31)]; }
    asm volatile("s_waitcnt lgkmcnt(0)" ::: "memory");
    int r0 = n0;
    if (mode == 1) { const int col = col0 + n0; r0 = col < DFF ? 256 * (col >> 7) + (col & 127) : 256 * ((col - DFF) >> 7) + 128 + ((col - DFF) & 127); }
    const int cch = lane & 7;
#pragma unroll
    for (int j = 0; j < 4; ++j) { const int n = (lane >> 3) + 8 * j; const LAS float* sp = scr + (8 * cch) * 33 + n;
        u32x4 o; o.x = cvt_pk(sp[0 * 33], sp[1 * 33]); o.y = cvt_pk(sp[2 * 33], sp[3 * 33]); o.z = cvt_pk(sp[4 * 33], sp[5 * 33]); o.w = cvt_pk(sp[6 * 33], sp[7 * 33]);
        *(u32x4*)(WT + (size_t)(r0 + n) * K + k0 + 8 * cch) = o; }
    asm volatile("s_waitcnt lgkmcnt(0)" ::: "memory");
}
template <int NR, int NC>
__device__ __forceinline__ void gemv_block(const LAS float* sv, LAS float* red, const float* W, int ldw, int col0, const float* bias, float* out, int ldo) {
    const int tid = threadIdx.x, w = tid >> 6, lane = tid & 63, col = lane % NC, kk = lane / NC;
    float acc[NR];
#pragma unroll
    for (int r = 0; r < NR; ++r) acc[r] = 0.f;
    if (kk < 2) {
#pragma unroll 4
        for (int j = 0; j < 64; ++j) { const int k = 128 * w + 2 * j + kk; const float wv = W[(size_t)k * ldw + col0 + col];
#pragma unroll
            for (int r = 0; r < NR; ++r) acc[r] += sv[r * 1024 + k] * wv; }
    }
#pragma unroll
    for (int r = 0; r < NR; ++r) { const float o = __shfl(acc[r], (lane + NC) & 63); if (lane < NC) red[(w * NR + r) * 32 + col] = acc[r] + o; }
    __syncthreads();
    if (tid < NR * NC) { const int r = tid / NC, cidx = tid % NC; float t = 0.f;
#pragma unroll
        for (int ww = 0; ww < 8; ++ww) t += red[(ww * NR + r) * 32 + cidx];
        out[(size_t)r * ldo + col0 + cidx] = t + (bias ? bias[col0 + cidx] : 0.f); }
    __syncthreads();
}
struct P0Args { const float *c, *cctx, *w_ada, *b_ada, *w_in, *w_ba, *w_bb, *w_out, *w_f1, *w_f2, *w_sp; };
__device__ __forceinline__ void p0_phase(LAS unsigned char* lds, unsigned char* ws, const P0Args& A, int G, int vcu) {
    const int tid = threadIdx.x, w = __builtin_amdgcn_readfirstlane(tid >> 6), lane = tid & 63;
    LAS float* scr = (LAS float*)(lds + w * 8448);
    LAS float* sv = (LAS float*)(lds + 69632);
    LAS float* red = (LAS float*)(lds + 69632 + 36864);
    for (int i = tid; i < 9 * 1024; i += 512) { const int r = i >> 10, k = i & 1023; const float v = r < 8 ? A.c[r * 1024 + k] : A.cctx[k]; sv[i] = v / (1.f + __expf(-v)); }
    __syncthreads();
    for (int cb = vcu; cb < 256; cb += G) gemv_block<9, 24>(sv, red, A.w_ada, 6144, 24 * cb, A.b_ada, (float*)(ws + WS_MOD), 6144);
    const int gw = vcu * 8 + w, NGW = G * 8; int base = 0;
#define TR_JOB(Wp, K_, ldw_, col0_, ncols_, dst_, mode_) do { const int nblk_ = (ncols_) / 32, items_ = ((K_) / 64) * nblk_; \
        for (int it_ = ((gw - base) % NGW + NGW) % NGW; it_ < items_; it_ += NGW) tr_item(Wp, K_, ldw_, col0_, dst_, mode_, scr, it_, nblk_, lane); base = (base + items_) % NGW; } while (0)
    bf16* WT1A = (bf16*)(ws + WS_WT1A); bf16* WT1B = (bf16*)(ws + WS_WT1B);
    TR_JOB(A.w_in, 1024, NIN, C_Q, 512, WT1A, 0); TR_JOB(A.w_in, 1024, NIN, C_K, 512, WT1A + 512 * 1024, 0); TR_JOB(A.w_in, 1024, NIN, C_AF, 32, WT1A + 1024 * 1024, 0);
    TR_JOB(A.w_in, 1024, NIN, C_VV, 1024, (bf16*)(ws + WS_WTVV), 0); TR_JOB(A.w_in, 1024, NIN, C_VA, 1024, (bf16*)(ws + WS_WTVA), 0);
    TR_JOB(A.w_in, 1024, NIN, C_U, 1024, WT1B, 0); TR_JOB(A.w_in, 1024, NIN, C_R, 1024, WT1B + 1024 * 1024, 0); TR_JOB(A.w_in, 1024, NIN, C_GA, 1024, WT1B + 2048 * 1024, 0); TR_JOB(A.w_in, 1024, NIN, C_GB, 1024, WT1B + 3072 * 1024, 0);
    TR_JOB(A.w_ba, 1024, 1024, 0, 1024, (bf16*)(ws + WS_WTA), 0); TR_JOB(A.w_bb, 1024, 1024, 0, 1024, (bf16*)(ws + WS_WTB), 0); TR_JOB(A.w_out, 1024, 1024, 0, 1024, (bf16*)(ws + WS_WTO), 0);
    TR_JOB(A.w_f1, 1024, 2 * DFF, 0, 2 * DFF, (bf16*)(ws + WS_WTF1), 1);
    TR_JOB(A.w_f2, DFF, 1024, 0, 1024, (bf16*)(ws + WS_WTF2), 0);
#undef TR_JOB
    { u32x4* z = (u32x4*)(WT1A + 1056 * 1024); const u32x4 zero = {0u, 0u, 0u, 0u}; for (int i = vcu * 512 + tid; i < 224 * 1024 / 8; i += G * 512) z[i] = zero; }
    for (int i = vcu * 512 + tid; i < 8 * 8 * 4 * 64; i += G * 512) { const int ln = i & 63, sidx = (i >> 6) & 3, pt = (i >> 8) & 7, g = i >> 11;
        const float* src = A.w_sp + ((size_t)g * 128 + 16 * pt + (ln & 15)) * 128 + 32 * sidx + 8 * (ln >> 4);
        const f32x4 a = *(const f32x4*)src, b = *(const f32x4*)(src + 4);
        u32x4 o; o.x = cvt_pk(a[0], a[1]); o.y = cvt_pk(a[2], a[3]); o.z = cvt_pk(b[0], b[1]); o.w = cvt_pk(b[2], b[3]);
        ((u32x4*)(ws + WS_WSPF))[i] = o; }
    __syncthreads();
}
__device__ __forceinline__ float wsum(float v) {
#pragma unroll
    for (int o = 1; o < 64; o <<= 1) v += __shfl_xor(v, o);
    return v;
}
__device__ __forceinline__ void p1_phase(LAS unsigned char* lds, unsigned char* ws, const float* x, const float* ctx, const float* n1g, const float* n2g, const float* w_f1, int G, int vcu) {
    const int tid = threadIdx.x, w = __builtin_amdgcn_readfirstlane(tid >> 6), lane = tid & 63;
    const float* MOD = (const float*)(ws + WS_MOD); bf16* H = (bf16*)(ws + WS_H);
    const int gw = vcu * 8 + w, NGW = G * 8;
    for (int row = gw; row < M; row += NGW) {
        const float* xr = row < ML ? x + (size_t)row * D : ctx + (size_t)(row - ML) * D; const int mr = row < ML ? row / T : 8;
        f32x4 v[4]; float ss = 0.f;
#pragma unroll
        for (int j = 0; j < 4; ++j) { v[j] = *(const f32x4*)(xr + 4 * lane + 256 * j); ss += (v[j][0] * v[j][0] + v[j][1] * v[j][1]) + (v[j][2] * v[j][2] + v[j][3] * v[j][3]); }
        const float rstd = rsqrtf(wsum(ss) * (1.f / D) + EPS);
#pragma unroll
        for (int j = 0; j < 4; ++j) { const int cidx = 4 * lane + 256 * j; const f32x4 g = *(const f32x4*)(n1g + cidx), sh = *(const f32x4*)(MOD + mr * 6144 + cidx), sc = *(const f32x4*)(MOD + mr * 6144 + 1024 + cidx);
            const f32x4 y = v[j] * rstd * g * (sc + 1.0f) + sh; u32x2 o; o.x = cvt_pk(y[0], y[1]); o.y = cvt_pk(y[2], y[3]); *(u32x2*)(H + (size_t)row * D + cidx) = o; }
    }
    for (int i = vcu * 512 + tid; i < 8 * 1024; i += G * 512) ((float*)(ws + WS_GV2))[i] = n2g[i & 1023] * (1.f + MOD[(i >> 10) * 6144 + 4096 + (i & 1023)]);
    LAS float* sv = (LAS float*)lds; LAS float* red = (LAS float*)(lds + 32768);
    for (int i = tid; i < 8 * 1024; i += 512) sv[i] = MOD[(i >> 10) * 6144 + 3072 + (i & 1023)];
    __syncthreads();
    for (int cb = vcu; cb < 256; cb += G) gemv_block<8, 22>(sv, red, w_f1, 2 * DFF, 22 * cb, nullptr, (float*)(ws + WS_CV), 2 * DFF);
}
__device__ __forceinline__ void mix_phase(LAS unsigned char* lds, unsigned char* ws, const float* lng, const float* lnb, const float* bsp, const float* gain, int G, int vcu) {
    const int tid = threadIdx.x, w = __builtin_amdgcn_readfirstlane(tid >> 6), lane = tid & 63, lc = lane & 15, lg = lane >> 4;
    const bf16* GVT = (const bf16*)(ws + WS_GVT); bf16* U = (bf16*)(ws + WS_U); const u32x4* WSPF = (const u32x4*)(ws + WS_WSPF);
    LAS unsigned char* WB = lds;
    LAS float* RS = (LAS float*)(lds + 32768);
    LAS float* RQ = (LAS float*)(lds + 32768 + 4096);
    LAS float* MR = (LAS float*)(lds + 32768 + 8192);
    for (int ch = vcu; ch < ML / 128; ch += G) {
        const int tok0 = ch * 128;
        {
            const int tp = tid & 63, cs = tid >> 6; float s0 = 0.f, s1 = 0.f, q0 = 0.f, q1 = 0.f;
            const bf16* gp = GVT + (size_t)(cs * 128) * ML + tok0 + 2 * tp;
#pragma unroll 8
            for (int cc = 0; cc < 128; ++cc) { const unsigned v = *(const unsigned*)(gp + (size_t)cc * ML); const float a = lo16(v), b = hi16(v); s0 += a; q0 += a * a; s1 += b; q1 += b * b; }
            RS[cs * 128 + 2 * tp] = s0; RS[cs * 128 + 2 * tp + 1] = s1; RQ[cs * 128 + 2 * tp] = q0; RQ[cs * 128 + 2 * tp + 1] = q1;
        }
        __syncthreads();
        if (tid < 128) { float sx = 0.f, qx = 0.f;
#pragma unroll
            for (int k = 0; k < 8; ++k) { sx += RS[k * 128 + tid]; qx += RQ[k * 128 + tid]; }
            const float mean = sx * (1.f / 1024.f), var = fmaxf(qx * (1.f / 1024.f) - mean * mean, 0.f); MR[2 * tid] = mean; MR[2 * tid + 1] = rsqrtf(var + EPS); }
        for (int g = 0; g < 8; ++g) {
            __syncthreads();
#pragma unroll
            for (int k = 0; k < 4; ++k) *(LAS u32x4*)(WB + (tid + 512 * k) * 16) = WSPF[g * 2048 + tid + 512 * k];
            __syncthreads();
            const int chn = g * 128 + 16 * w + lc; const float gg = lng[chn], bb = lnb[chn];
            bf16x8 af[4];
#pragma unroll
            for (int sidx = 0; sidx < 4; ++sidx) { const int q0 = 32 * sidx + 8 * lg; const u32x4 raw = *(const u32x4*)(GVT + (size_t)chn * ML + tok0 + q0);
                const unsigned rw[4] = {raw.x, raw.y, raw.z, raw.w}; float y[8];
#pragma unroll
                for (int e = 0; e < 4; ++e) { const f32x4 mr = *(const LAS f32x4*)(MR + 2 * (q0 + 2 * e));
                    y[2 * e] = (lo16(rw[e]) - mr[0]) * mr[1] * gg + bb; y[2 * e + 1] = (hi16(rw[e]) - mr[2]) * mr[3] * gg + bb; }
                u32x4 t; t.x = cvt_pk(y[0], y[1]); t.y = cvt_pk(y[2], y[3]); t.z = cvt_pk(y[4], y[5]); t.w = cvt_pk(y[6], y[7]); af[sidx] = __builtin_bit_cast(bf16x8, t); }
#pragma unroll
            for (int pt = 0; pt < 8; ++pt) { f32x4 d = (f32x4){0.f, 0.f, 0.f, 0.f};
#pragma unroll
                for (int sidx = 0; sidx < 4; ++sidx) { const bf16x8 bf = *(const LAS bf16x8*)(WB + ((pt * 4 + sidx) * 64 + lane) * 16); d = __builtin_amdgcn_mfma_f32_16x16x32_bf16(af[sidx], bf, d, 0, 0, 0); }
                const int p = 16 * pt + lc; const float bs = bsp[g * 128 + p];
                bf16* up = U + (size_t)(tok0 + p) * D + g * 128 + 16 * w + 4 * lg; const u32x2 uv = *(const u32x2*)up;
                u32x2 o; o.x = cvt_pk(lo16(uv.x) * (d[0] + bs), hi16(uv.x) * (d[1] + bs)); o.y = cvt_pk(lo16(uv.y) * (d[2] + bs), hi16(uv.y) * (d[3] + bs)); *(u32x2*)up = o; }
        }
        __syncthreads();
    }
    bf16* OF = (bf16*)(ws + WS_OF); const bf16* OB = (const bf16*)(ws + WS_OB); const bf16* R = (const bf16*)(ws + WS_R);
    const int gw = vcu * 8 + w, NGW = G * 8;
    for (int row = gw; row < ML; row += NGW) {
        const size_t o = (size_t)row * VW + 16 * lane; float v[16], r[16]; float ss = 0.f;
#pragma unroll
        for (int hv = 0; hv < 2; ++hv) { const u32x4 a = *(const u32x4*)(OF + o + 8 * hv), b = *(const u32x4*)(OB + o + 8 * hv), rr = *(const u32x4*)(R + o + 8 * hv);
            const unsigned aw[4] = {a.x, a.y, a.z, a.w}, bw[4] = {b.x, b.y, b.z, b.w}, rw[4] = {rr.x, rr.y, rr.z, rr.w};
#pragma unroll
            for (int e = 0; e < 4; ++e) { v[8 * hv + 2 * e] = lo16(aw[e]) + lo16(bw[e]); v[8 * hv + 2 * e + 1] = hi16(aw[e]) + hi16(bw[e]); r[8 * hv + 2 * e] = lo16(rw[e]); r[8 * hv + 2 * e + 1] = hi16(rw[e]); } }
#pragma unroll
        for (int e = 0; e < 16; ++e) ss += v[e] * v[e];
        ss += __shfl_xor(ss, 1); ss += __shfl_xor(ss, 2); ss += __shfl_xor(ss, 4); ss += __shfl_xor(ss, 8);
        const float rstd = rsqrtf(ss * (1.f / DV) + EPS);
#pragma unroll
        for (int hv = 0; hv < 2; ++hv) { const f32x4 g0 = *(const f32x4*)(gain + 16 * lane + 8 * hv), g1 = *(const f32x4*)(gain + 16 * lane + 8 * hv + 4); float y[8];
#pragma unroll
            for (int e = 0; e < 4; ++e) { y[e] = v[8 * hv + e] * rstd * g0[e] * r[8 * hv + e]; y[4 + e] = v[8 * hv + 4 + e] * rstd * g1[e] * r[8 * hv + 4 + e]; }
            u32x4 t; t.x = cvt_pk(y[0], y[1]); t.y = cvt_pk(y[2], y[3]); t.z = cvt_pk(y[4], y[5]); t.w = cvt_pk(y[6], y[7]); *(u32x4*)(OF + o + 8 * hv) = t; }
    }
}
__device__ __forceinline__ void fin_phase(float* X, const float* g, int G, int vcu) {
    const int w = threadIdx.x >> 6, lane = threadIdx.x & 63, gw = vcu * 8 + w, NGW = G * 8;
    for (int row = gw; row < ML; row += NGW) { float* xr = X + (size_t)row * D; f32x4 v[4]; float ss = 0.f;
#pragma unroll
        for (int j = 0; j < 4; ++j) { v[j] = *(const f32x4*)(xr + 4 * lane + 256 * j); ss += (v[j][0] * v[j][0] + v[j][1] * v[j][1]) + (v[j][2] * v[j][2] + v[j][3] * v[j][3]); }
        const float rstd = rsqrtf(wsum(ss) * (1.f / D) + EPS);
#pragma unroll
        for (int j = 0; j < 4; ++j) *(f32x4*)(xr + 4 * lane + 256 * j) = v[j] * rstd * *(const f32x4*)(g + 4 * lane + 256 * j); }
}
}

constexpr int NWAVES = 8, LDS_BYTES = 147456;
#ifndef PG8_SP2
#define PG8_SP2 true
#endif
#ifndef PG8_ALIGN
#define PG8_ALIGN true
#endif
enum Phase { PH_P0 = 0, PH_P1 = 1, PH_G1A = 2, PH_PRE = 3, PH_SCAN = 4, PH_G1B = 5, PH_MIX = 6, PH_MRG = 7, PH_WOUT = 8, PH_FF1 = 9, PH_FF2 = 10, PH_FIN = 11, PH_END = 12 };
constexpr int CW_BAR = 4096;
constexpr int MISC_OFF = LDS_BYTES - 256;
struct Args { const float* in[24]; float* out; unsigned char* ws; int ph_lo, ph_hi; };
__global__ void __launch_bounds__(NWAVES * 64, 2) mega_fwd(Args a) {
    extern __shared__ __attribute__((aligned(16))) unsigned char lds_raw[];
    LAS unsigned char* lds = (LAS unsigned char*)lds_raw;
    unsigned char* ws = a.ws;
    const int G = gridDim.x, c = blockIdx.x;
    const int vcu = (G % 8 == 0) ? (c % 8) * (G / 8) + c / 8 : c;
    const char* Hc = (const char*)(ws + WS_H);
    volatile LAS unsigned* MISC = (volatile LAS unsigned*)(lds + MISC_OFF);
    if (threadIdx.x < 64) MISC[threadIdx.x] = 0u;
    __syncthreads();
    XcdBarrier bar; bar.bar = (unsigned*)(ws + WS_CTL) + CW_BAR; bar.x = 0; bar.st = nullptr;
    const bool multi = a.ph_hi - a.ph_lo > 1;
    if (multi) bar = xcd_barrier_post((unsigned*)(ws + WS_CTL) + CW_BAR, MISC + 8);
#define IN(k) (a.ph_lo <= (k) && (k) < a.ph_hi)
#define SEAM(k) do { if (IN(k) && IN((k) + 1)) xcd_barrier(bar); } while (0)
    if (IN(PH_P0)) { thin::P0Args pa{a.in[1], a.in[3], a.in[4], a.in[5], a.in[7], a.in[17], a.in[18], a.in[19], a.in[21], a.in[22], a.in[10]}; thin::p0_phase(lds, ws, pa, G, vcu); }
    SEAM(PH_P0);
    if (IN(PH_P1)) thin::p1_phase(lds, ws, a.in[0], a.in[2], a.in[6], a.in[20], a.in[21], G, vcu);
    SEAM(PH_P1);
    if (IN(PH_G1A)) {
        pg8::Order1A S{Hc, (const char*)(ws + WS_WT1A), (const char*)(ws + WS_WTVV), (char*)(ws + WS_Q), (char*)(ws + WS_K), (char*)(ws + WS_AF), (char*)(ws + WS_VVT), G, c};
        pg8::EpiAct E;
        pg8::gemm_phase<pg8::EpiAct, pg8::Order1A, PG8_ALIGN, PG8_SP2>(lds, 1024, S, E);
    }
    SEAM(PH_G1A);
    if (IN(PH_PRE)) { gla::prepass_phase(lds, ws, a.in[12], a.in[13], a.in[14], a.in[15], G, c); __syncthreads(); }
    SEAM(PH_PRE);
    if (IN(PH_SCAN)) { gla::scan_phase(lds, ws, G, c); __syncthreads(); }
    SEAM(PH_SCAN);
    if (IN(PH_G1B)) {
        pg8::Order1B S{Hc, (const char*)(ws + WS_WT1B), (const char*)(ws + WS_WTVA), (char*)(ws + WS_U), (char*)(ws + WS_R), (char*)a.out, (char*)a.out + (size_t)ML * D * 2, (char*)(ws + WS_GVT), G, c};
        pg8::EpiAct E;
        pg8::gemm_phase<pg8::EpiAct, pg8::Order1B, PG8_ALIGN, PG8_SP2>(lds, 1024, S, E);
    }
    SEAM(PH_G1B);
    if (IN(PH_MIX)) thin::mix_phase(lds, ws, a.in[8], a.in[9], a.in[11], a.in[16], G, vcu);
    SEAM(PH_MIX);
    if (IN(PH_MRG)) {
        { pg8::OrderGrid S{(const char*)(ws + WS_U), (const char*)(ws + WS_WTA), 128, 4, 1024, G, c};
          pg8::EpiY1 E{(const bf16*)a.out, (float*)(ws + WS_Y1)};
          pg8::gemm_phase<pg8::EpiY1, pg8::OrderGrid, PG8_ALIGN, PG8_SP2>(lds, 1024, S, E); }
        { pg8::OrderGrid S{(const char*)(ws + WS_OF), (const char*)(ws + WS_WTB), 128, 4, 1024, G, c};
          pg8::EpiY E{(const bf16*)a.out + (size_t)ML * D, (const float*)(ws + WS_Y1), (bf16*)(ws + WS_Y)};
          pg8::gemm_phase<pg8::EpiY, pg8::OrderGrid, PG8_ALIGN, PG8_SP2>(lds, 1024, S, E); }
    }
    SEAM(PH_MRG);
    if (IN(PH_WOUT)) {
        pg8::OrderGrid S{(const char*)(ws + WS_Y), (const char*)(ws + WS_WTO), 128, 4, 1024, G, c};
        pg8::EpiRes2 E{a.in[0], (const float*)(ws + WS_MOD), (const float*)(ws + WS_GV2), (float*)(ws + WS_X1), (bf16*)(ws + WS_A2), (unsigned long long*)(ws + WS_ROWSS)};
        pg8::gemm_phase<pg8::EpiRes2, pg8::OrderGrid, PG8_ALIGN, PG8_SP2>(lds, 1024, S, E);
    }
    SEAM(PH_WOUT);
    if (IN(PH_FF1)) {
        pg8::OrderGrid S{(const char*)(ws + WS_A2), (const char*)(ws + WS_WTF1), 128, 22, 1024, G, c};
        pg8::EpiSwi2 E{(bf16*)(ws + WS_HB), (const unsigned long long*)(ws + WS_ROWSS), (const float*)(ws + WS_CV)};
        pg8::gemm_phase<pg8::EpiSwi2, pg8::OrderGrid, PG8_ALIGN, PG8_SP2>(lds, 1024, S, E);
    }
    SEAM(PH_FF1);
    if (IN(PH_FF2)) {
        pg8::OrderGrid S{(const char*)(ws + WS_HB), (const char*)(ws + WS_WTF2), 128, 4, DFF, G, c};
        pg8::EpiRes E{(const float*)(ws + WS_X1), (const float*)(ws + WS_MOD), a.out, 5120};
        pg8::gemm_phase<pg8::EpiRes, pg8::OrderGrid, PG8_ALIGN, PG8_SP2>(lds, DFF, S, E);
    }
    SEAM(PH_FF2);
    if (IN(PH_FIN)) thin::fin_phase(a.out, a.in[23], G, vcu);
#undef IN
#undef SEAM
}
static int g_grid = 0;
static void run_mega(hipStream_t stream, void* const* d_in, void* d_out, void* d_ws, int lo, int hi) {
    Args a{}; for (int i = 0; i < 24; ++i) a.in[i] = (const float*)d_in[i];
    a.out = (float*)d_out; a.ws = (unsigned char*)d_ws; a.ph_lo = lo; a.ph_hi = hi;
    hipLaunchKernelGGL(mega_fwd, dim3(g_grid), dim3(NWAVES * 64), LDS_BYTES, stream, a);
}

template <class Epi, bool DUAL = false>
static void run_gemm(hipStream_t s, const bf16* A, const bf16* Bt, int Mrows, int N, int K, const Epi& e) {
    hipLaunchKernelGGL((nv_gemm<Epi, DUAL>), dim3((N + 63) / 64, Mrows / 64), dim3(256), 0, s, A, Bt, Mrows, N, K, 0, e);
}
static void run_tr(hipStream_t s, const float* W, int K, int ldw, int col0, int ncols, bf16* WT) {
    hipLaunchKernelGGL(nv_transpose, dim3(ncols / 32, K / 32), dim3(256), 0, s, W, K, ldw, col0, ncols, WT);
}

extern "C" void kernel_launch(void* const* d_in, const int* in_sizes, int n_in, void* d_out, int out_size, void* d_ws, size_t ws_size, hipStream_t stream) {
    if (n_in != 24 || out_size != ML * D || ws_size < WS_END) { fprintf(stderr, "kernel_launch: unexpected sizes n_in %d out %d ws %zu\n", n_in, out_size, ws_size); return; }
    const float* x = (const float*)d_in[0]; const float* c = (const float*)d_in[1]; const float* ctx = (const float*)d_in[2]; const float* cctx = (const float*)d_in[3];
    const float* w_ada = (const float*)d_in[4]; const float* b_ada = (const float*)d_in[5]; const float* norm1_g = (const float*)d_in[6]; const float* w_in = (const float*)d_in[7];
    const float* ln_v_g = (const float*)d_in[8]; const float* ln_v_b = (const float*)d_in[9]; const float* w_sp = (const float*)d_in[10]; const float* b_sp = (const float*)d_in[11];
    const float* w_af = (const float*)d_in[12]; const float* b_af = (const float*)d_in[13]; const float* w_ab = (const float*)d_in[14]; const float* b_ab = (const float*)d_in[15];
    const float* gla_g = (const float*)d_in[16]; const float* w_ba = (const float*)d_in[17]; const float* w_bb = (const float*)d_in[18]; const float* w_out = (const float*)d_in[19];
    const float* norm2_g = (const float*)d_in[20]; const float* w_f1 = (const float*)d_in[21]; const float* w_f2 = (const float*)d_in[22]; const float* fin_g = (const float*)d_in[23];
    unsigned char* ws = (unsigned char*)d_ws; float* out = (float*)d_out;
    if (g_grid == 0) {
        int dev = 0, cus = 0, per_cu = 0;
        hipGetDevice(&dev); hipDeviceGetAttribute(&cus, hipDeviceAttributeMultiprocessorCount, dev);
        hipFuncSetAttribute((const void*)mega_fwd, hipFuncAttributeMaxDynamicSharedMemorySize, LDS_BYTES);
        hipOccupancyMaxActiveBlocksPerMultiprocessor(&per_cu, (const void*)mega_fwd, NWAVES * 64, LDS_BYTES);
        (void)hipGetLastError();
        if (per_cu < 1) fprintf(stderr, "kernel_launch: occupancy query says %d blocks/CU\n", per_cu);
        g_grid = cus;
    }
    bf16 *WT1A = (bf16*)(ws + WS_WT1A), *WTVV = (bf16*)(ws + WS_WTVV), *WT1B = (bf16*)(ws + WS_WT1B), *WTVA = (bf16*)(ws + WS_WTVA), *WTA = (bf16*)(ws + WS_WTA), *WTB = (bf16*)(ws + WS_WTB),
         *WTO = (bf16*)(ws + WS_WTO), *WTF1 = (bf16*)(ws + WS_WTF1), *WTF2 = (bf16*)(ws + WS_WTF2);
    float* MOD = (float*)(ws + WS_MOD); float* LNST = (float*)(ws + WS_LNST);
    bf16 *H = (bf16*)(ws + WS_H), *Q = (bf16*)(ws + WS_Q), *Kb = (bf16*)(ws + WS_K), *VVT = (bf16*)(ws + WS_VVT), *OF = (bf16*)(ws + WS_OF), *OB = (bf16*)(ws + WS_OB), *U = (bf16*)(ws + WS_U),
         *GVT = (bf16*)(ws + WS_GVT), *R = (bf16*)(ws + WS_R), *Y = (bf16*)(ws + WS_Y), *A2 = (bf16*)(ws + WS_A2), *HB = (bf16*)(ws + WS_HB);
    float *AF = (float*)(ws + WS_AF), *Y1 = (float*)(ws + WS_Y1), *X1 = (float*)(ws + WS_X1);
    bf16 *GA = (bf16*)d_out, *GB = (bf16*)d_out + (size_t)ML * D;
    hipMemsetAsync(ws + WS_CTL, 0, 1 * MiB, stream);
#ifndef MK_ONE_LAUNCH
#define MK_ONE_LAUNCH 1
#endif
    if (MK_ONE_LAUNCH) run_mega(stream, d_in, d_out, d_ws, 0, PH_END);
    else for (int p = 0; p < PH_END; ++p) run_mega(stream, d_in, d_out, d_ws, p, p + 1);
}
```

Baseline: 1.813 ms.

## Fuse merge GEMMs with kept accumulator, fold final norm into FF2, restage GLA V

The two merge-phase GEMMs become one interleaved GEMM that keeps the accumulator between the A and B units. The ratio GA/GB is folded in as a rescale, so the fp32 Y1 intermediate is no longer written and read back. The final RMSNorm phase is removed and done in the FF2 epilogue, using row sum-of-squares atomics and a per-row-block spin counter. V is now written in a chunk-tiled layout and staged into LDS by a dedicated prefetch wave in the GLA scan, and the scan loop software-pipelines its LDS fragment loads. LDS grows, and the FF2 epilogue now spin-waits, which risks stalls or deadlock if not all 32 tiles of a row block are co-resident.

```diff
diff --git a/kernel.hip b/kernel.hip
--- a/kernel.hip
+++ b/kernel.hip
@@ -343,8 +343,10 @@
             }
         }
         if constexpr (ALIGN_EPI) { if (wr == 0) PG8_BAR; }
-        E(acc, cur, wr, wc, fr, fq);
+        bool keep = false;
+        if constexpr (Epi::CHAIN) { E.chain(acc, cur, wr, wc, fr, fq); keep = Epi::KEEP && (cur.aux == 0); } else E(acc, cur, wr, wc, fr, fq);
         if (!has_next) break;
+        if (!keep) {
 #pragma unroll
         for (int a = 0; a < 2; ++a)
 #pragma unroll
@@ -353,6 +355,7 @@
                 for (int m = 0; m < 4; ++m)
 #pragma unroll
                     for (int n = 0; n < 2; ++n) acc[a][b][m][n] = (f32x4){0.f, 0.f, 0.f, 0.f};
+        }
         cur = nxt; cA = nA; cB = nB; ++ui;
         if constexpr (ALIGN_EPI) { if (wr == 1) PG8_BAR; }
     }
@@ -371,10 +374,10 @@
 #undef PG8_SCHED
 }
 
-enum Act { ACT_NONE = 0, ACT_GELU = 1, ACT_SILU = 2, ACT_SIGM = 3, ACT_QSC = 4, ACT_AF32 = 5 };
-struct EpiAct {
+enum Act { ACT_NONE = 0, ACT_GELU = 1, ACT_SILU = 2, ACT_SIGM = 3, ACT_QSC = 4, ACT_AF32 = 5, ACT_VT = 6 };
+struct EpiAct { static constexpr bool CHAIN = false;
     template <int ACT> __device__ __forceinline__ void run(const f32x4 (&acc)[2][2][4][2], const Unit& u, int r0, int c0) const {
-        bf16_t* O = (bf16_t*)u.pO;
+        bf16_t* O = (bf16_t*)u.pO; if (ACT == ACT_VT) c0 = (c0 >> 6) * 65536 + (c0 & 63);
 #pragma unroll
         for (int ai = 0; ai < 2; ++ai)
 #pragma unroll
@@ -391,7 +394,7 @@
                         for (int j = 0; j < 4; ++j) { v0[j] = sigm(v0[j]); v1[j] = sigm(v1[j]); } }
                     if (ACT == ACT_QSC) { v0 = v0 * 0.08838834764831845f; v1 = v1 * 0.08838834764831845f; }
                     u32x4 w; w.x = cvt_pk_bf16(v0[0], v0[1]); w.y = cvt_pk_bf16(v0[2], v0[3]); w.z = cvt_pk_bf16(v1[0], v1[1]); w.w = cvt_pk_bf16(v1[2], v1[3]);
-                    *(u32x4*)(rowp + bj * HALF) = w; } }
+                    *(u32x4*)(rowp + (ACT == ACT_VT ? bj * 2 * 65536 : bj * HALF)) = w; } }
     }
     __device__ __forceinline__ void operator()(const f32x4 (&acc)[2][2][4][2], const Unit& u, int wr, int wc, int fr, int fq) const {
         const int r0 = wr * 64 + fr, c0 = wc * 32 + 8 * fq;
@@ -401,6 +404,7 @@
         case ACT_SILU: run<ACT_SILU>(acc, u, r0, c0); break;
         case ACT_SIGM: run<ACT_SIGM>(acc, u, r0, c0); break;
         case ACT_QSC:  run<ACT_QSC>(acc, u, r0, c0); break;
+        case ACT_VT:   run<ACT_VT>(acc, u, r0, c0); break;
         default:
             if (wc == 0) { float* O = (float*)u.pO;
 #pragma unroll
@@ -412,40 +416,38 @@
         }
     }
 };
-struct EpiY1 { const bf16_t* G; float* Y1;
-    __device__ __forceinline__ void operator()(const f32x4 (&acc)[2][2][4][2], const Unit& u, int wr, int wc, int fr, int fq) const {
+struct EpiMrg { static constexpr bool CHAIN = true, KEEP = true; const bf16_t* GA; const bf16_t* GB; bf16_t* Y;
+    __device__ __forceinline__ void chain(f32x4 (&acc)[2][2][4][2], const Unit& u, int wr, int wc, int fr, int fq) const {
         const size_t o0 = (size_t)(u.pm * BM + wr * 64 + fr) * 1024 + u.pn * BM + wc * 32 + 8 * fq;
-#pragma unroll
-        for (int ai = 0; ai < 2; ++ai)
-#pragma unroll
-            for (int m = 0; m < 4; ++m)
-#pragma unroll
-                for (int bj = 0; bj < 2; ++bj) { const size_t o = o0 + (size_t)(ai * HALF + m * 16) * 1024 + bj * HALF;
-                    const u32x4 g = *(const u32x4*)(G + o);
-                    f32x4 v0 = acc[ai][bj][m][0], v1 = acc[ai][bj][m][1];
-                    v0[0] *= __uint_as_float(g.x << 16); v0[1] *= __uint_as_float(g.x & 0xffff0000u); v0[2] *= __uint_as_float(g.y << 16); v0[3] *= __uint_as_float(g.y & 0xffff0000u);
-                    v1[0] *= __uint_as_float(g.z << 16); v1[1] *= __uint_as_float(g.z & 0xffff0000u); v1[2] *= __uint_as_float(g.w << 16); v1[3] *= __uint_as_float(g.w & 0xffff0000u);
-                    *(f32x4*)(Y1 + o) = v0; *(f32x4*)(Y1 + o + 4) = v1; }
+        if (u.aux == 0) {
+#pragma unroll
+            for (int ai = 0; ai < 2; ++ai)
+#pragma unroll
+                for (int m = 0; m < 4; ++m)
+#pragma unroll
+                    for (int bj = 0; bj < 2; ++bj) { const size_t o = o0 + (size_t)(ai * HALF + m * 16) * 1024 + bj * HALF;
+                        const u32x4 a = *(const u32x4*)(GA + o), b = *(const u32x4*)(GB + o);
+                        const unsigned aw[4] = {a.x, a.y, a.z, a.w}, bw[4] = {b.x, b.y, b.z, b.w};
+#pragma unroll
+                        for (int e = 0; e < 4; ++e) { const float r0 = __uint_as_float(aw[e] << 16) * __builtin_amdgcn_rcpf(__uint_as_float(bw[e] << 16)), r1 = __uint_as_float(aw[e] & 0xffff0000u) * __builtin_amdgcn_rcpf(__uint_as_float(bw[e] & 0xffff0000u));
+                            if (e < 2) { acc[ai][bj][m][0][2 * e] *= r0; acc[ai][bj][m][0][2 * e + 1] *= r1; } else { acc[ai][bj][m][1][2 * e - 4] *= r0; acc[ai][bj][m][1][2 * e - 3] *= r1; } } }
+        } else {
+#pragma unroll
+            for (int ai = 0; ai < 2; ++ai)
+#pragma unroll
+                for (int m = 0; m < 4; ++m)
+#pragma unroll
+                    for (int bj = 0; bj < 2; ++bj) { const size_t o = o0 + (size_t)(ai * HALF + m * 16) * 1024 + bj * HALF;
+                        const u32x4 g = *(const u32x4*)(GB + o);
+                        f32x4 v0 = acc[ai][bj][m][0], v1 = acc[ai][bj][m][1];
+                        v0[0] *= __uint_as_float(g.x << 16); v0[1] *= __uint_as_float(g.x & 0xffff0000u); v0[2] *= __uint_as_float(g.y << 16); v0[3] *= __uint_as_float(g.y & 0xffff0000u);
+                        v1[0] *= __uint_as_float(g.z << 16); v1[1] *= __uint_as_float(g.z & 0xffff0000u); v1[2] *= __uint_as_float(g.w << 16); v1[3] *= __uint_as_float(g.w & 0xffff0000u);
+                        u32x4 w; w.x = cvt_pk_bf16(v0[0], v0[1]); w.y = cvt_pk_bf16(v0[2], v0[3]); w.z = cvt_pk_bf16(v1[0], v1[1]); w.w = cvt_pk_bf16(v1[2], v1[3]);
+                        *(u32x4*)(Y + o) = w; }
+        }
     }
 };
-struct EpiY { const bf16_t* G; const float* Y1; bf16_t* Y;
-    __device__ __forceinline__ void operator()(const f32x4 (&acc)[2][2][4][2], const Unit& u, int wr, int wc, int fr, int fq) const {
-        const size_t o0 = (size_t)(u.pm * BM + wr * 64 + fr) * 1024 + u.pn * BM + wc * 32 + 8 * fq;
-#pragma unroll
-        for (int ai = 0; ai < 2; ++ai)
-#pragma unroll
-            for (int m = 0; m < 4; ++m)
-#pragma unroll
-                for (int bj = 0; bj < 2; ++bj) { const size_t o = o0 + (size_t)(ai * HALF + m * 16) * 1024 + bj * HALF;
-                    const u32x4 g = *(const u32x4*)(G + o); const f32x4 y0 = *(const f32x4*)(Y1 + o), y1 = *(const f32x4*)(Y1 + o + 4);
-                    f32x4 v0 = acc[ai][bj][m][0], v1 = acc[ai][bj][m][1];
-                    v0[0] = y0[0] + v0[0] * __uint_as_float(g.x << 16); v0[1] = y0[1] + v0[1] * __uint_as_float(g.x & 0xffff0000u); v0[2] = y0[2] + v0[2] * __uint_as_float(g.y << 16); v0[3] = y0[3] + v0[3] * __uint_as_float(g.y & 0xffff0000u);
-                    v1[0] = y1[0] + v1[0] * __uint_as_float(g.z << 16); v1[1] = y1[1] + v1[1] * __uint_as_float(g.z & 0xffff0000u); v1[2] = y1[2] + v1[2] * __uint_as_float(g.w << 16); v1[3] = y1[3] + v1[3] * __uint_as_float(g.w & 0xffff0000u);
-                    u32x4 w; w.x = cvt_pk_bf16(v0[0], v0[1]); w.y = cvt_pk_bf16(v0[2], v0[3]); w.z = cvt_pk_bf16(v1[0], v1[1]); w.w = cvt_pk_bf16(v1[2], v1[3]);
-                    *(u32x4*)(Y + o) = w; }
-    }
-};
-struct EpiRes { const float* X; const float* MOD; float* O; int goff;
+struct EpiRes { const float* X; static constexpr bool CHAIN = false; const float* MOD; float* O; int goff;
     __device__ __forceinline__ void operator()(const f32x4 (&acc)[2][2][4][2], const Unit& u, int wr, int wc, int fr, int fq) const {
         const int cb = u.pn * BM + wc * 32 + 8 * fq; const size_t o0 = (size_t)(u.pm * BM + wr * 64 + fr) * 1024 + cb;
         const float* gp = MOD + ((u.pm * BM) / T) * 6144 + goff + cb;
@@ -462,7 +464,46 @@
                     *(f32x4*)(O + o) = x0 + g[bj][0] * acc[ai][bj][m][0]; *(f32x4*)(O + o + 4) = x1 + g[bj][1] * acc[ai][bj][m][1]; }
     }
 };
-struct EpiSwi { bf16_t* HBp;
+struct EpiFin { static constexpr bool CHAIN = true, KEEP = false; const float* X1; const float* MOD; const float* FG; float* O; unsigned long long* ROWSS2; unsigned* CNT;
+    __device__ __forceinline__ void chain(f32x4 (&acc)[2][2][4][2], const Unit& u, int wr, int wc, int fr, int fq) const {
+        const int cb = u.pn * BM + wc * 32 + 8 * fq, r0 = u.pm * BM + wr * 64 + fr; const size_t o0 = (size_t)r0 * 1024 + cb;
+        const float* gp = MOD + ((u.pm * BM) / T) * 6144 + 5120 + cb;
+        {   f32x4 g[2][2];
+#pragma unroll
+            for (int bj = 0; bj < 2; ++bj) { g[bj][0] = *(const f32x4*)(gp + bj * HALF); g[bj][1] = *(const f32x4*)(gp + bj * HALF + 4); }
+#pragma unroll
+            for (int ai = 0; ai < 2; ++ai)
+#pragma unroll
+                for (int m = 0; m < 4; ++m) { float ss = 0.f;
+#pragma unroll
+                    for (int bj = 0; bj < 2; ++bj) { const size_t o = o0 + (size_t)(ai * HALF + m * 16) * 1024 + bj * HALF;
+                        const f32x4 x0 = *(const f32x4*)(X1 + o) + g[bj][0] * acc[ai][bj][m][0], x1 = *(const f32x4*)(X1 + o + 4) + g[bj][1] * acc[ai][bj][m][1];
+                        acc[ai][bj][m][0] = x0; acc[ai][bj][m][1] = x1;
+                        ss += (x0[0] * x0[0] + x0[1] * x0[1]) + (x0[2] * x0[2] + x0[3] * x0[3]) + (x1[0] * x1[0] + x1[1] * x1[1]) + (x1[2] * x1[2] + x1[3] * x1[3]); }
+                    ss += __shfl_xor(ss, 16); ss += __shfl_xor(ss, 32);
+                    if (fq == 0) atomicAdd(ROWSS2 + r0 + ai * HALF + m * 16, (unsigned long long)(ss * 1073741824.0f));
+                    asm volatile("" ::: "memory"); }
+        }
+        asm volatile("s_waitcnt vmcnt(0)" ::: "memory");
+        unsigned* cnt = CNT + 64 * u.pm;
+        if ((threadIdx.x & 63) == 0) __hip_atomic_fetch_add(cnt, 1u, __ATOMIC_RELAXED, __HIP_MEMORY_SCOPE_AGENT);
+        {   unsigned spins = 0;
+            while ((unsigned)__builtin_amdgcn_readfirstlane(__hip_atomic_load(cnt, __ATOMIC_RELAXED, __HIP_MEMORY_SCOPE_AGENT)) < 32u) { __builtin_amdgcn_s_sleep(2); if (++spins > (1u << 22)) break; }
+            __builtin_amdgcn_fence(__ATOMIC_ACQUIRE, "agent"); }
+        f32x4 fg[2][2];
+#pragma unroll
+        for (int bj = 0; bj < 2; ++bj) { fg[bj][0] = *(const f32x4*)(FG + cb + bj * HALF); fg[bj][1] = *(const f32x4*)(FG + cb + bj * HALF + 4); }
+#pragma unroll
+        for (int ai = 0; ai < 2; ++ai)
+#pragma unroll
+            for (int m = 0; m < 4; ++m) { const unsigned long long tot = __hip_atomic_load(ROWSS2 + r0 + ai * HALF + m * 16, __ATOMIC_RELAXED, __HIP_MEMORY_SCOPE_AGENT);
+                const float rs = __builtin_amdgcn_rsqf((float)tot * (1.0f / (1073741824.0f * 1024.0f)) + EPS);
+#pragma unroll
+                for (int bj = 0; bj < 2; ++bj) { const size_t o = o0 + (size_t)(ai * HALF + m * 16) * 1024 + bj * HALF;
+                    *(f32x4*)(O + o) = acc[ai][bj][m][0] * rs * fg[bj][0]; *(f32x4*)(O + o + 4) = acc[ai][bj][m][1] * rs * fg[bj][1]; } }
+    }
+};
+struct EpiSwi { bf16_t* HBp; static constexpr bool CHAIN = false;
     __device__ __forceinline__ void operator()(const f32x4 (&acc)[2][2][4][2], const Unit& u, int wr, int wc, int fr, int fq) const {
         const size_t o0 = (size_t)(u.pm * BM + wr * 64 + fr) * DFF + u.pn * HALF + wc * 32 + 8 * fq;
 #pragma unroll
@@ -476,7 +517,7 @@
     }
 };
 
-struct EpiRes2 { const float* X; const float* MOD; const float* GV2; float* X1; bf16_t* A2; unsigned long long* ROWSS;
+struct EpiRes2 { static constexpr bool CHAIN = false; const float* X; const float* MOD; const float* GV2; float* X1; bf16_t* A2; unsigned long long* ROWSS;
     __device__ __forceinline__ void operator()(const f32x4 (&acc)[2][2][4][2], const Unit& u, int wr, int wc, int fr, int fq) const {
         const int cb = u.pn * BM + wc * 32 + 8 * fq, bidx = (u.pm * BM) / T; const int r0 = u.pm * BM + wr * 64 + fr; const size_t o0 = (size_t)r0 * 1024 + cb;
         const float* gp = MOD + bidx * 6144 + 2048 + cb; const float* vp = GV2 + bidx * 1024 + cb;
@@ -499,7 +540,7 @@
                 if (fq == 0) atomicAdd(ROWSS + r0 + ai * HALF + m * 16, (unsigned long long)(ss * 1073741824.0f)); }
     }
 };
-struct EpiSwi2 { bf16_t* HBp; const unsigned long long* ROWSS; const float* CV;
+struct EpiSwi2 { static constexpr bool CHAIN = false; bf16_t* HBp; const unsigned long long* ROWSS; const float* CV;
     __device__ __forceinline__ void operator()(const f32x4 (&acc)[2][2][4][2], const Unit& u, int wr, int wc, int fr, int fq) const {
         const int r0 = u.pm * BM + wr * 64 + fr, cc = u.pn * HALF + wc * 32 + 8 * fq, bidx = (u.pm * BM) / T;
         const size_t o0 = (size_t)r0 * DFF + cc;
@@ -523,6 +564,15 @@
         const int nig = 8 * nN, gid = w / nig, fm = gid * 8, gsz = (nM - fm) < 8 ? (nM - fm) : 8;
         u.pm = fm + ((w % nig) % gsz); u.pn = (w % nig) / gsz;
         u.pA = A + (size_t)u.pm * 256 * K * 2; u.pB = Bt + (size_t)u.pn * 256 * K * 2; u.pO = nullptr; u.ldc = 0; u.act = 0; u.aux = 0; return true;
+    }
+};
+struct OrderMrg { const char* A0; const char* B0; const char* A1; const char* B1; int G, c;
+    __device__ __forceinline__ bool next(int i, Unit& u) const {
+        constexpr int nM = 128, nN = 4, nwg = nM * nN; const long L = (long)(i >> 1) * G + c; if (L >= nwg) return false;
+        const int w = xcd_remap((int)L, nwg);
+        const int nig = 8 * nN, gid = w / nig, fm = gid * 8;
+        u.pm = fm + ((w % nig) & 7); u.pn = (w % nig) >> 3; u.aux = i & 1;
+        u.pA = ((i & 1) ? A1 : A0) + (size_t)u.pm * 256 * 1024 * 2; u.pB = ((i & 1) ? B1 : B0) + (size_t)u.pn * 256 * 1024 * 2; u.pO = nullptr; u.ldc = 0; u.act = 0; return true;
     }
 };
 struct Order1A { const char* H; const char* WT1A; const char* WTVV; char* Q; char* Kb; char* AFp; char* VVT; int G, c;
@@ -536,7 +586,7 @@
         else { w -= 1176; tok = 128 + (w & 7); col = w >> 3; swapped = true; }
         u.pm = tok; u.pn = col; u.aux = 0;
         const char* hp = H + (size_t)tok * 256 * 1024 * 2;
-        if (swapped) { u.pA = WTVV + (size_t)col * 256 * 1024 * 2; u.pB = hp; u.pO = VVT + ((size_t)(col * 256) * M + tok * 256) * 2; u.ldc = M; u.act = ACT_NONE; }
+        if (swapped) { u.pA = WTVV + (size_t)col * 256 * 1024 * 2; u.pB = hp; u.pO = VVT + ((size_t)(tok * 4) * 65536 + (size_t)(col * 256) * 64) * 2; u.ldc = 64; u.act = ACT_VT; }
         else { u.pA = hp; u.pB = WT1A + (size_t)col * 256 * 1024 * 2;
             if (col < 2) { u.pO = Q + ((size_t)(tok * 256) * QKW + col * 256) * 2; u.ldc = QKW; u.act = ACT_QSC; }
             else if (col < 4) { u.pO = Kb + ((size_t)(tok * 256) * QKW + (col - 2) * 256) * 2; u.ldc = QKW; u.act = ACT_NONE; }
@@ -570,6 +620,7 @@
 typedef unsigned u32x4 __attribute__((ext_vector_type(4)));
 typedef unsigned u32x2 __attribute__((ext_vector_type(2)));
 constexpr int PKG_L_BYTES = 41984, PKG_C_BYTES = 17408, OFF_EL = 0, OFF_KS = 1024, OFF_QD = 17408, OFF_AT = 33792;
+constexpr int SLOT_BYTES = PKG_L_BYTES + 8192, OFF_V = PKG_L_BYTES;
 constexpr size_t WS_PKGC = 487 * MiB;
 static_assert(WS_PKG + (size_t)64 * 64 * PKG_L_BYTES <= WS_OF && WS_PKGC + (size_t)64 * 4 * PKG_C_BYTES <= WS_END, "package regions");
 constexpr float LOG2E = 1.44269504088896f;
@@ -691,58 +742,99 @@
         const int seq = item >> 2, vs = item & 3, dir = seq >> 5, b = (seq >> 2) & 7, h = seq & 3;
         bf16* O = (bf16*)(ws + (dir ? WS_OB : WS_OF));
         auto chunk_of = [&](int st) { return st < 4 ? (dir ? 3 - st : st) : 4 + (dir ? 63 - (st - 4) : st - 4); };
-        if (w >= 4) {
+        if (w == 7) {
+            constexpr int LOOK = 4;
+            LAS unsigned char* dummy = lds + 3 * SLOT_BYTES;
+            auto warm = [&](int st) { if (st >= 68) return; const int ch = chunk_of(st); const char* pk = pkg_ptr(ws, seq, ch);
+                const int per = ch < 4 ? 4 : 10, last = ch < 4 ? 16 : 40;
+                for (int p = 0; p < per; ++p) __builtin_amdgcn_global_load_lds((const unsigned*)(pk + (vs * per + p) * 1024 + lane * 16), (LAS unsigned*)dummy, 16, 0, 0);
+                if (vs == 3) __builtin_amdgcn_global_load_lds((const unsigned*)(pk + last * 1024 + lane * 16), (LAS unsigned*)dummy, 16, 0, 0); };
+            for (int st = 2; st < LOOK; ++st) warm(st);
+            for (int st = 0; st < 68; ++st) { __builtin_amdgcn_s_barrier(); warm(st + LOOK); }
+            asm volatile("s_waitcnt vmcnt(0)" ::: "memory");
+            __builtin_amdgcn_s_barrier();
+        } else if (w >= 4) {
             const int lw = w - 4;
-            auto issue = [&](int st) { const int ch = chunk_of(st); const char* pk = pkg_ptr(ws, seq, ch); LAS unsigned char* dst = lds + (st % 3) * PKG_L_BYTES;
-                const int np = ch < 4 ? 4 : 10;
-                for (int p = 0; p < np; ++p) { const int piece = lw + 4 * p; __builtin_amdgcn_global_load_lds((const unsigned*)(pk + piece * 1024 + lane * 16), (LAS unsigned*)(dst + piece * 1024), 16, 0, 0); }
-                const int piece = ch < 4 ? 16 : 40; __builtin_amdgcn_global_load_lds((const unsigned*)(pk + piece * 1024 + lane * 16), (LAS unsigned*)(dst + piece * 1024), 16, 0, 0); };
+            const int nv = lw < 2 ? 3 : 2;
+            auto npieces = [&](int ch) { const int tot = ch < 4 ? 17 : 41; return (tot - lw + 2) / 3 + nv; };
+            auto issue = [&](int st) { const int ch = chunk_of(st); const char* pk = pkg_ptr(ws, seq, ch); LAS unsigned char* dst = lds + (st % 3) * SLOT_BYTES;
+                const int tot = ch < 4 ? 17 : 41;
+                for (int piece = lw; piece < tot; piece += 3) __builtin_amdgcn_global_load_lds((const unsigned*)(pk + piece * 1024 + lane * 16), (LAS unsigned*)(dst + piece * 1024), 16, 0, 0);
+                const int trow = ch < 4 ? ML + b * TC + ch * 64 : b * T + (ch - 4) * 64;
+                const bf16* vsrc = VVT + ((size_t)(trow >> 6) * 1024 + h * DV + vs * 64) * 64 + lane * 8;
+                for (int p = lw; p < 8; p += 3) __builtin_amdgcn_global_load_lds((const unsigned*)(vsrc + p * 512), (LAS unsigned*)(dst + OFF_V + p * 1024), 16, 0, 0); };
             issue(0); issue(1);
             for (int st = 0; st < 68; ++st) {
-                if (st + 1 < 68) { if (chunk_of(st + 1) < 4) asm volatile("s_waitcnt vmcnt(5)" ::: "memory"); else asm volatile("s_waitcnt vmcnt(11)" ::: "memory"); }
-                else asm volatile("s_waitcnt vmcnt(0)" ::: "memory");
+                const int nn = st + 1 < 68 ? npieces(chunk_of(st + 1)) : 0;
+                if (nn == 17) asm volatile("s_waitcnt vmcnt(17)" ::: "memory"); else if (nn == 15) asm volatile("s_waitcnt vmcnt(15)" ::: "memory");
+                else if (nn == 9) asm volatile("s_waitcnt vmcnt(9)" ::: "memory"); else if (nn == 7) asm volatile("s_waitcnt vmcnt(7)" ::: "memory"); else asm volatile("s_waitcnt vmcnt(0)" ::: "memory");
                 __builtin_amdgcn_s_barrier();
                 if (st + 2 < 68) issue(st + 2);
             }
             __builtin_amdgcn_s_barrier();
         } else {
             const int dvb = vs * 64 + 16 * w;
-            const bf16* vrow = VVT + (size_t)(h * DV + dvb + lc) * M;
             f32x4 S[8];
 #pragma unroll
             for (int t = 0; t < 8; ++t) S[t] = (f32x4){0.f, 0.f, 0.f, 0.f};
-            auto row_of = [&](int st) { const int ch = chunk_of(st); return ch < 4 ? ML + b * TC + ch * 64 : b * T + (ch - 4) * 64; };
-            auto load_v = [&](int st, bf16x8 (&vf)[2]) { const bf16* p = vrow + row_of(st);
-#pragma unroll
-                for (int sp = 0; sp < 2; ++sp) { const u32x2 x0 = *(const u32x2*)(p + 32 * sp + 4 * lg), x1 = *(const u32x2*)(p + 32 * sp + 16 + 4 * lg);
-                    u32x4 t; t.x = x0.x; t.y = x0.y; t.z = x1.x; t.w = x1.y; vf[sp] = __builtin_bit_cast(bf16x8, t); } };
-            bf16x8 vf[2], vn[2];
-            load_v(0, vf);
+#define GLA_FRAG(off) (*(const LAS bf16x8*)(base + (off) + lane * 16))
+#define GLA_PIN() __builtin_amdgcn_sched_barrier(0)
             for (int st = 0; st < 68; ++st) {
-                if (st + 1 < 68) load_v(st + 1, vn);
                 GLA_BAR();
-                const LAS unsigned char* base = lds + (st % 3) * PKG_L_BYTES;
+                const LAS unsigned char* base = lds + (st % 3) * SLOT_BYTES;
                 const int ch = chunk_of(st);
+                bf16x8 vf[2];
+                {   const LAS unsigned char* vp = base + OFF_V + (16 * w + lc) * 128 + 8 * lg;
+                    const u32x2 x0 = *(const LAS u32x2*)vp, x1 = *(const LAS u32x2*)(vp + 32), x2 = *(const LAS u32x2*)(vp + 64), x3 = *(const LAS u32x2*)(vp + 96);
+                    u32x4 t0, t1; t0.x = x0.x; t0.y = x0.y; t0.z = x1.x; t0.w = x1.y; t1.x = x2.x; t1.y = x2.y; t1.z = x3.x; t1.w = x3.y; vf[0] = __builtin_bit_cast(bf16x8, t0); vf[1] = __builtin_bit_cast(bf16x8, t1); }
+                f32x4 el[8]; bf16x8 ks[8][2];
                 if (ch >= 4) {
+                    bf16x8 qa[4][6];
+#pragma unroll
+                    for (int it = 0; it < 4; ++it) {
+#pragma unroll
+                        for (int s = 0; s < 4; ++s) qa[it][s] = GLA_FRAG(OFF_QD + (it * 4 + s) * 1024);
+#pragma unroll
+                        for (int s2 = 0; s2 < 2; ++s2) qa[it][4 + s2] = GLA_FRAG(OFF_AT + (it * 2 + s2) * 1024); }
+                    GLA_PIN();
                     bf16x8 sa[4];
 #pragma unroll
                     for (int s = 0; s < 4; ++s) { u32x4 t; t.x = cvt_pk(S[2 * s][0], S[2 * s][1]); t.y = cvt_pk(S[2 * s][2], S[2 * s][3]); t.z = cvt_pk(S[2 * s + 1][0], S[2 * s + 1][1]); t.w = cvt_pk(S[2 * s + 1][2], S[2 * s + 1][3]); sa[s] = __builtin_bit_cast(bf16x8, t); }
                     const int row0 = b * T + (ch - 4) * 64;
-#pragma unroll
-                    for (int it = 0; it < 4; ++it) { f32x4 o = (f32x4){0.f, 0.f, 0.f, 0.f};
-#pragma unroll
-                        for (int s = 0; s < 4; ++s) { const bf16x8 qf = *(const LAS bf16x8*)(base + OFF_QD + (it * 4 + s) * 1024 + lane * 16); o = __builtin_amdgcn_mfma_f32_16x16x32_bf16(sa[s], qf, o, 0, 0, 0); }
-#pragma unroll
-                        for (int s2 = 0; s2 < 2; ++s2) { const bf16x8 af = *(const LAS bf16x8*)(base + OFF_AT + (it * 2 + s2) * 1024 + lane * 16); o = __builtin_amdgcn_mfma_f32_16x16x32_bf16(vf[s2], af, o, 0, 0, 0); }
-                        u32x2 ow; ow.x = cvt_pk(o[0], o[1]); ow.y = cvt_pk(o[2], o[3]);
+                    f32x4 o[4];
+#pragma unroll
+                    for (int it = 0; it < 2; ++it) { o[it] = (f32x4){0.f, 0.f, 0.f, 0.f};
+#pragma unroll
+                        for (int s = 0; s < 4; ++s) o[it] = __builtin_amdgcn_mfma_f32_16x16x32_bf16(sa[s], qa[it][s], o[it], 0, 0, 0);
+#pragma unroll
+                        for (int s2 = 0; s2 < 2; ++s2) o[it] = __builtin_amdgcn_mfma_f32_16x16x32_bf16(vf[s2], qa[it][4 + s2], o[it], 0, 0, 0); }
+                    GLA_PIN();
+#pragma unroll
+                    for (int t = 0; t < 4; ++t) { el[t] = *(const LAS f32x4*)(base + OFF_EL + (16 * t + 4 * lg) * 4); ks[t][0] = GLA_FRAG(OFF_KS + (t * 2) * 1024); ks[t][1] = GLA_FRAG(OFF_KS + (t * 2 + 1) * 1024); }
+                    GLA_PIN();
+#pragma unroll
+                    for (int it = 2; it < 4; ++it) { o[it] = (f32x4){0.f, 0.f, 0.f, 0.f};
+#pragma unroll
+                        for (int s = 0; s < 4; ++s) o[it] = __builtin_amdgcn_mfma_f32_16x16x32_bf16(sa[s], qa[it][s], o[it], 0, 0, 0);
+#pragma unroll
+                        for (int s2 = 0; s2 < 2; ++s2) o[it] = __builtin_amdgcn_mfma_f32_16x16x32_bf16(vf[s2], qa[it][4 + s2], o[it], 0, 0, 0); }
+                    GLA_PIN();
+#pragma unroll
+                    for (int t = 4; t < 8; ++t) { el[t] = *(const LAS f32x4*)(base + OFF_EL + (16 * t + 4 * lg) * 4); ks[t][0] = GLA_FRAG(OFF_KS + (t * 2) * 1024); ks[t][1] = GLA_FRAG(OFF_KS + (t * 2 + 1) * 1024); }
+#pragma unroll
+                    for (int it = 0; it < 4; ++it) { u32x2 ow; ow.x = cvt_pk(o[it][0], o[it][1]); ow.y = cvt_pk(o[it][2], o[it][3]);
                         *(u32x2*)(O + (size_t)(row0 + 16 * it + lc) * VW + h * DV + dvb + 4 * lg) = ow; }
+                    GLA_PIN();
+                } else {
+#pragma unroll
+                    for (int t = 0; t < 8; ++t) { el[t] = *(const LAS f32x4*)(base + OFF_EL + (16 * t + 4 * lg) * 4); ks[t][0] = GLA_FRAG(OFF_KS + (t * 2) * 1024); ks[t][1] = GLA_FRAG(OFF_KS + (t * 2 + 1) * 1024); }
+                    GLA_PIN();
                 }
 #pragma unroll
-                for (int t = 0; t < 8; ++t) { const f32x4 el = *(const LAS f32x4*)(base + OFF_EL + (16 * t + 4 * lg) * 4); S[t] = S[t] * el;
-#pragma unroll
-                    for (int sp = 0; sp < 2; ++sp) { const bf16x8 kf = *(const LAS bf16x8*)(base + OFF_KS + (t * 2 + sp) * 1024 + lane * 16); S[t] = __builtin_amdgcn_mfma_f32_16x16x32_bf16(kf, vf[sp], S[t], 0, 0, 0); } }
-                vf[0] = vn[0]; vf[1] = vn[1];
+                for (int t = 0; t < 8; ++t) { S[t] = S[t] * el[t]; S[t] = __builtin_amdgcn_mfma_f32_16x16x32_bf16(ks[t][0], vf[0], S[t], 0, 0, 0); S[t] = __builtin_amdgcn_mfma_f32_16x16x32_bf16(ks[t][1], vf[1], S[t], 0, 0, 0); }
             }
+#undef GLA_FRAG
+#undef GLA_PIN
             GLA_BAR();
         }
     }
@@ -983,14 +1075,15 @@
 }
 }
 
-constexpr int NWAVES = 8, LDS_BYTES = 147456;
+constexpr int NWAVES = 8, LDS_BYTES = 163840;
 #ifndef PG8_SP2
 #define PG8_SP2 true
 #endif
 #ifndef PG8_ALIGN
 #define PG8_ALIGN true
 #endif
-enum Phase { PH_P0 = 0, PH_P1 = 1, PH_G1A = 2, PH_PRE = 3, PH_SCAN = 4, PH_G1B = 5, PH_MIX = 6, PH_MRG = 7, PH_WOUT = 8, PH_FF1 = 9, PH_FF2 = 10, PH_FIN = 11, PH_END = 12 };
+enum Phase { PH_P0 = 0, PH_P1 = 1, PH_G1A = 2, PH_PRE = 3, PH_SCAN = 4, PH_G1B = 5, PH_MIX = 6, PH_MRG = 7, PH_WOUT = 8, PH_FF1 = 9, PH_FF2 = 10, PH_END = 11 };
+constexpr int CW_FINCNT = 32768;
 constexpr int CW_BAR = 4096;
 constexpr int MISC_OFF = LDS_BYTES - 256;
 struct Args { const float* in[24]; float* out; unsigned char* ws; int ph_lo, ph_hi; };
@@ -1032,12 +1125,9 @@
     if (IN(PH_MIX)) thin::mix_phase(lds, ws, a.in[8], a.in[9], a.in[11], a.in[16], G, vcu);
     SEAM(PH_MIX);
     if (IN(PH_MRG)) {
-        { pg8::OrderGrid S{(const char*)(ws + WS_U), (const char*)(ws + WS_WTA), 128, 4, 1024, G, c};
-          pg8::EpiY1 E{(const bf16*)a.out, (float*)(ws + WS_Y1)};
-          pg8::gemm_phase<pg8::EpiY1, pg8::OrderGrid, PG8_ALIGN, PG8_SP2>(lds, 1024, S, E); }
-        { pg8::OrderGrid S{(const char*)(ws + WS_OF), (const char*)(ws + WS_WTB), 128, 4, 1024, G, c};
-          pg8::EpiY E{(const bf16*)a.out + (size_t)ML * D, (const float*)(ws + WS_Y1), (bf16*)(ws + WS_Y)};
-          pg8::gemm_phase<pg8::EpiY, pg8::OrderGrid, PG8_ALIGN, PG8_SP2>(lds, 1024, S, E); }
+        pg8::OrderMrg S{(const char*)(ws + WS_U), (const char*)(ws + WS_WTA), (const char*)(ws + WS_OF), (const char*)(ws + WS_WTB), G, c};
+        pg8::EpiMrg E{(const bf16*)a.out, (const bf16*)a.out + (size_t)ML * D, (bf16*)(ws + WS_Y)};
+        pg8::gemm_phase<pg8::EpiMrg, pg8::OrderMrg, PG8_ALIGN, PG8_SP2>(lds, 1024, S, E);
     }
     SEAM(PH_MRG);
     if (IN(PH_WOUT)) {
@@ -1054,11 +1144,9 @@
     SEAM(PH_FF1);
     if (IN(PH_FF2)) {
         pg8::OrderGrid S{(const char*)(ws + WS_HB), (const char*)(ws + WS_WTF2), 128, 4, DFF, G, c};
-        pg8::EpiRes E{(const float*)(ws + WS_X1), (const float*)(ws + WS_MOD), a.out, 5120};
-        pg8::gemm_phase<pg8::EpiRes, pg8::OrderGrid, PG8_ALIGN, PG8_SP2>(lds, DFF, S, E);
-    }
-    SEAM(PH_FF2);
-    if (IN(PH_FIN)) thin::fin_phase(a.out, a.in[23], G, vcu);
+        pg8::EpiFin E{(const float*)(ws + WS_X1), (const float*)(ws + WS_MOD), a.in[23], a.out, (unsigned long long*)(ws + WS_ROWSS2), (unsigned*)(ws + WS_CTL) + CW_FINCNT};
+        pg8::gemm_phase<pg8::EpiFin, pg8::OrderGrid, PG8_ALIGN, PG8_SP2>(lds, DFF, S, E);
+    }
 #undef IN
 #undef SEAM
 }
@@ -1106,6 +1194,9 @@
 #ifndef MK_ONE_LAUNCH
 #define MK_ONE_LAUNCH 1
 #endif
+#ifndef MK_REP
+#define MK_REP 0
+#endif
     if (MK_ONE_LAUNCH) run_mega(stream, d_in, d_out, d_ws, 0, PH_END);
-    else for (int p = 0; p < PH_END; ++p) run_mega(stream, d_in, d_out, d_ws, p, p + 1);
-}
+    else for (int p = 0; p < PH_END; ++p) { run_mega(stream, d_in, d_out, d_ws, p, p + 1); if ((MK_REP >> p) & 1) run_mega(stream, d_in, d_out, d_ws, p, p + 1); }
+}
```

Result: faster. 1.729 ms (-4.7%).
